# Kernel tuning notes

Measured on AMD Instinct MI355X. Metric: run time of the kernel, lower is better.

## Reference

```python
"""Two layers of a chunk-causal hybrid streaming-encoder trunk.

Each layer: h = RMSNorm_pre(x); one combined input projection of h feeds three parallel
token mixers (A: chunked gMLP spatial gating, B: multi-head latent attention with a
decoupled rotary key, C: RG-LRU recurrence after a width-4 causal depthwise conv), each
multiplied by its own SiLU gate path, projected to D_MODEL, merged by per-channel sigmoid
gates (also columns of the combined projection), passed through one output projection,
RMSNorm_post, and added to the residual.

Input  x: (BATCH, SEQ, D_MODEL) float32.  Output: (BATCH, SEQ, D_MODEL).
All per-layer parameters are stacked along a leading DEPTH axis.
"""
import math
import jax, jax.numpy as jnp
from jax import lax
import numpy as np


D_MODEL = 1024
BATCH = 8
SEQ = 2048
DEPTH = 2

CHUNK = 64
EPS = 1e-6

GM_WIDTH = 1024
GM_GROUPS = 4
GM_BLOCK = 128

MLA_HEADS = 8
MLA_NOPE = 128
MLA_ROPE = 64
MLA_VDIM = 128
MLA_QK_DIM = MLA_NOPE + MLA_ROPE
MLA_Q_RANK = 384
MLA_KV_RANK = 256
MLA_WIDTH = MLA_HEADS * MLA_VDIM
ROPE_THETA = 10000.0
Q_BLOCK = 128

LRU_WIDTH = 1280
LRU_BLOCKS = 16
LRU_BW = LRU_WIDTH // LRU_BLOCKS
LRU_C = 8.0
CONV_W = 4

IN_SIZES = (GM_WIDTH, GM_WIDTH, GM_WIDTH, MLA_Q_RANK, MLA_KV_RANK, MLA_ROPE, MLA_WIDTH,
            LRU_WIDTH, LRU_WIDTH, D_MODEL, D_MODEL, D_MODEL)
N_IN = sum(IN_SIZES)


def _split_points():
    return [int(s) for s in np.cumsum(IN_SIZES)[:-1]]


def rmsnorm(x, g):
    xf = x.astype(jnp.float32)
    y = xf * lax.rsqrt(jnp.mean(xf * xf, axis=-1, keepdims=True) + EPS)
    return (y * g.astype(jnp.float32)).astype(x.dtype)


def layernorm(x, g, b):
    xf = x.astype(jnp.float32)
    mu = jnp.mean(xf, axis=-1, keepdims=True)
    var = jnp.mean(jnp.square(xf - mu), axis=-1, keepdims=True)
    y = (xf - mu) * lax.rsqrt(var + EPS)
    return (y * g.astype(jnp.float32) + b.astype(jnp.float32)).astype(x.dtype)


def rope(t, cos, sin):
    half = t.shape[-1] // 2
    t1, t2 = t[..., :half], t[..., half:]
    return jnp.concatenate([t1 * cos - t2 * sin, t2 * cos + t1 * sin], axis=-1)


def gmlp_spatial(u, v, ln_g, ln_b, ws, bs):
    B, S, _ = v.shape
    v = layernorm(v, ln_g, ln_b)
    vb = v.reshape(B, S // GM_BLOCK, GM_BLOCK, GM_GROUPS, GM_WIDTH // GM_GROUPS)
    idx = jnp.arange(GM_BLOCK)
    mask = (idx[None, :] // CHUNK) <= (idx[:, None] // CHUNK)
    ws_m = jnp.where(mask[None], ws, jnp.zeros_like(ws))
    sv = jnp.einsum('gij,bnjgc->bnigc', ws_m, vb) + bs.T[None, None, :, :, None]
    return u * sv.reshape(B, S, GM_WIDTH)


def mla_attention(c_q, c_kv, k_rope_in, q_norm_g, w_uq, kv_norm_g, w_ukv):
    B, S, _ = c_q.shape
    H = MLA_HEADS
    q = (rmsnorm(c_q, q_norm_g) @ w_uq).reshape(B, S, H, MLA_QK_DIM)
    kv = (rmsnorm(c_kv, kv_norm_g) @ w_ukv).reshape(B, S, H, MLA_NOPE + MLA_VDIM)
    q_nope, q_rope = q[..., :MLA_NOPE], q[..., MLA_NOPE:]
    k_nope, v = kv[..., :MLA_NOPE], kv[..., MLA_NOPE:]

    pos = jnp.arange(S, dtype=jnp.float32)
    inv_freq = ROPE_THETA ** (-jnp.arange(0, MLA_ROPE, 2, dtype=jnp.float32) / MLA_ROPE)
    ang = pos[:, None] * inv_freq[None, :]
    cos = jnp.cos(ang).astype(q.dtype)
    sin = jnp.sin(ang).astype(q.dtype)
    q_rope = rope(q_rope, cos[None, :, None, :], sin[None, :, None, :])
    k_rope = rope(k_rope_in, cos[None], sin[None])

    q = jnp.concatenate([q_nope, q_rope], axis=-1)
    k = jnp.concatenate([k_nope, jnp.broadcast_to(k_rope[:, :, None, :], (B, S, H, MLA_ROPE))], axis=-1)
    scale = 1.0 / math.sqrt(MLA_QK_DIM)
    nb = S // Q_BLOCK
    qb = q.reshape(B, nb, Q_BLOCK, H, MLA_QK_DIM).transpose(1, 0, 2, 3, 4)
    key_chunk = jnp.arange(S) // CHUNK

    def one_block(args):
        qi, bi = args
        s = jnp.einsum('bqhd,bkhd->bhqk', qi, k).astype(jnp.float32) * scale
        q_chunk = (bi * Q_BLOCK + jnp.arange(Q_BLOCK)) // CHUNK
        mask = key_chunk[None, :] <= q_chunk[:, None]
        s = jnp.where(mask[None, None], s, -1e30)
        p = jax.nn.softmax(s, axis=-1).astype(v.dtype)
        return jnp.einsum('bhqk,bkhd->bqhd', p, v)

    o = lax.map(one_block, (qb, jnp.arange(nb)))
    return o.transpose(1, 0, 2, 3, 4).reshape(B, S, MLA_WIDTH)


def rg_lru(x_c, conv_w, conv_b, w_a, b_a, w_x, b_x, lam):
    B, S, C = x_c.shape
    xc = lax.conv_general_dilated(
        x_c, conv_w[:, None, :].astype(x_c.dtype), window_strides=(1,), padding=[(CONV_W - 1, 0)],
        dimension_numbers=('NWC', 'WIO', 'NWC'), feature_group_count=C) + conv_b
    xb = xc.reshape(B, S, LRU_BLOCKS, LRU_BW)
    r = jax.nn.sigmoid(jnp.einsum('bshi,hij->bshj', xb, w_a).reshape(B, S, C) + b_a)
    i = jax.nn.sigmoid(jnp.einsum('bshi,hij->bshj', xb, w_x).reshape(B, S, C) + b_x)
    rf = r.astype(jnp.float32)
    log_a = -LRU_C * rf * jax.nn.softplus(-lam.astype(jnp.float32))
    a = jnp.exp(log_a)
    mult = jnp.sqrt(jnp.maximum(1.0 - jnp.exp(2.0 * log_a), 0.0))
    bterm = mult * (i.astype(jnp.float32) * xc.astype(jnp.float32))

    def combine(e1, e2):
        a1, b1 = e1
        a2, b2 = e2
        return a1 * a2, a2 * b1 + b2

    _, h = lax.associative_scan(combine, (a, bterm), axis=1)
    return h.astype(x_c.dtype)


def setup_inputs(seed: int = 0) -> dict:
    key = jax.random.key(seed)
    ks = iter(jax.random.split(key, 32))
    L, D = DEPTH, D_MODEL

    def nrm(shape, scale):
        return jax.random.normal(next(ks), shape, jnp.float32) * scale

    def gain(shape):
        return 1.0 + nrm(shape, 0.02)

    a_init = jax.random.uniform(next(ks), (L, LRU_WIDTH), jnp.float32, 0.9, 0.999)
    s = a_init ** (1.0 / LRU_C)
    lam = jnp.log(s) - jnp.log1p(-s)

    return {
        "x": nrm((BATCH, SEQ, D), 1.0),
        "pre_norm_g": gain((L, D)),
        "w_in": nrm((L, D, N_IN), D ** -0.5),
        "gm_ln_g": gain((L, GM_WIDTH)),
        "gm_ln_b": nrm((L, GM_WIDTH), 0.02),
        "gm_ws": nrm((L, GM_GROUPS, GM_BLOCK, GM_BLOCK), GM_BLOCK ** -0.5),
        "gm_bs": 1.0 + nrm((L, GM_GROUPS, GM_BLOCK), 0.02),
        "mla_q_norm_g": gain((L, MLA_Q_RANK)),
        "mla_w_uq": nrm((L, MLA_Q_RANK, MLA_HEADS * MLA_QK_DIM), MLA_Q_RANK ** -0.5),
        "mla_kv_norm_g": gain((L, MLA_KV_RANK)),
        "mla_w_ukv": nrm((L, MLA_KV_RANK, MLA_HEADS * (MLA_NOPE + MLA_VDIM)), MLA_KV_RANK ** -0.5),
        "lru_conv_w": nrm((L, CONV_W, LRU_WIDTH), CONV_W ** -0.5),
        "lru_conv_b": nrm((L, LRU_WIDTH), 0.01),
        "lru_w_a": nrm((L, LRU_BLOCKS, LRU_BW, LRU_BW), LRU_BW ** -0.5),
        "lru_b_a": nrm((L, LRU_WIDTH), 0.01),
        "lru_w_x": nrm((L, LRU_BLOCKS, LRU_BW, LRU_BW), LRU_BW ** -0.5),
        "lru_b_x": nrm((L, LRU_WIDTH), 0.01),
        "lru_lambda": lam,
        "w_proj_a": nrm((L, GM_WIDTH, D), GM_WIDTH ** -0.5),
        "w_proj_b": nrm((L, MLA_WIDTH, D), MLA_WIDTH ** -0.5),
        "w_proj_c": nrm((L, LRU_WIDTH, D), LRU_WIDTH ** -0.5),
        "w_out": nrm((L, D, D), D ** -0.5),
        "post_norm_g": gain((L, D)),
    }


def reference(x, pre_norm_g, w_in, gm_ln_g, gm_ln_b, gm_ws, gm_bs, mla_q_norm_g, mla_w_uq,
              mla_kv_norm_g, mla_w_ukv, lru_conv_w, lru_conv_b, lru_w_a, lru_b_a, lru_w_x,
              lru_b_x, lru_lambda, w_proj_a, w_proj_b, w_proj_c, w_out, post_norm_g):
    cuts = _split_points()
    for l in range(DEPTH):
        h = rmsnorm(x, pre_norm_g[l])
        proj = h @ w_in[l]
        (u, v, z_a, c_q, c_kv, k_rope, z_b, x_c, z_c,
         g_a, g_b, g_c) = jnp.split(proj, cuts, axis=-1)

        y_a = gmlp_spatial(u, v, gm_ln_g[l], gm_ln_b[l], gm_ws[l], gm_bs[l]) * jax.nn.silu(z_a)
        y_b = mla_attention(c_q, c_kv, k_rope, mla_q_norm_g[l], mla_w_uq[l],
                            mla_kv_norm_g[l], mla_w_ukv[l]) * jax.nn.silu(z_b)
        y_c = rg_lru(x_c, lru_conv_w[l], lru_conv_b[l], lru_w_a[l], lru_b_a[l],
                     lru_w_x[l], lru_b_x[l], lru_lambda[l]) * jax.nn.silu(z_c)

        merged = (jax.nn.sigmoid(g_a) * (y_a @ w_proj_a[l])
                  + jax.nn.sigmoid(g_b) * (y_b @ w_proj_b[l])
                  + jax.nn.sigmoid(g_c) * (y_c @ w_proj_c[l]))
        x = x + rmsnorm(merged @ w_out[l], post_norm_g[l])
    return x
```

## Files before the change

### kernel.hip

```cpp
#define MK_PROBE 0
#include <hip/hip_runtime.h>
#include <cstdio>
#include <cstdint>

#define LAS __attribute__((address_space(3)))
#define GAS __attribute__((address_space(1)))
typedef unsigned short bf16_t;
typedef short bf16x8 __attribute__((ext_vector_type(8)));
typedef short s16x4 __attribute__((ext_vector_type(4)));
typedef float f32x2 __attribute__((ext_vector_type(2)));
typedef float f32x4 __attribute__((ext_vector_type(4)));
typedef float f32x16 __attribute__((ext_vector_type(16)));
typedef unsigned u32x2 __attribute__((ext_vector_type(2)));
typedef unsigned u32x4 __attribute__((ext_vector_type(4)));
typedef __bf16 bf16x2_t __attribute__((ext_vector_type(2)));

__device__ __forceinline__ unsigned pk_bf16(float lo, float hi) { f32x2 v = {lo, hi}; bf16x2_t b = __builtin_convertvector(v, bf16x2_t); return __builtin_bit_cast(unsigned, b); }
__device__ __forceinline__ float bf_lo(unsigned w) { return __uint_as_float(w << 16); }
__device__ __forceinline__ float bf_hi(unsigned w) { return __uint_as_float(w & 0xffff0000u); }
__device__ __forceinline__ float bf1(bf16_t h) { return __uint_as_float(((unsigned)h) << 16); }
__device__ __forceinline__ bf16_t f2bf(float f) { return (bf16_t)(pk_bf16(f, 0.f) & 0xffffu); }
__device__ __forceinline__ float fsigmoid(float x) { return __builtin_amdgcn_rcpf(1.f + __expf(-x)); }
__device__ __forceinline__ float fsilu(float x) { return x * __builtin_amdgcn_rcpf(1.f + __expf(-x)); }
template <int XM> __device__ __forceinline__ float sx(float v) { return __int_as_float(__builtin_amdgcn_ds_swizzle(__float_as_int(v), (XM << 10) | 0x1f)); }
__device__ __forceinline__ float xsum32(float v) { auto rr = __builtin_amdgcn_permlane32_swap(__float_as_uint(v), __float_as_uint(v), false, false); return __uint_as_float(rr[0]) + __uint_as_float(rr[1]); }
__device__ __forceinline__ float wave_sum(float v) { v += sx<1>(v); v += sx<2>(v); v += sx<4>(v); v += sx<8>(v); v += sx<16>(v); return xsum32(v); }
#define LDS_WAIT() asm volatile("s_waitcnt lgkmcnt(0)" ::: "memory")
#define VM_WAIT() asm volatile("s_waitcnt vmcnt(0)" ::: "memory")

namespace g8 {
constexpr int BM = 256, BK = 64, HALF = 128, HTB = HALF * BK * 2, STAGE_BYTES = 8 * HTB, NXCD = 8, WGM = 8;
__host__ __device__ __forceinline__ int lds_byte(int r, int c) { const int st = (r >> 4) * 2 + (c >> 5), rr = r & 15, cc = c & 31, ob = rr * 64 + cc * 2; return st * 1024 + (ob ^ (((ob >> 9) & 1) << 5)); }
__host__ __device__ __forceinline__ void stage_rc(int b, int& R, int& C) { const int st = b / 1024, sb = b % 1024, swz = sb ^ (((sb >> 9) & 1) << 5); R = (st >> 1) * 16 + swz / 64; C = (st & 1) * 32 + (swz % 64) / 2; }
__host__ __device__ __forceinline__ int perm32(int rho) { const int n = rho >> 4, i = rho & 15; return 8 * (i >> 2) + 4 * n + (i & 3); }

struct UnitD { const char* A; const char* B; int nt, pm, pn, kind; };
constexpr int KEEP_ACC = 0x100;

struct TileOrder {
    int nM, nN, nwg, G, c;
    __device__ void init(int nM_, int nN_, int G_, int c_) { nM = nM_; nN = nN_; nwg = nM * nN; G = G_; c = c_; }
    __device__ bool tile(int i, int& pm, int& pn) const {
        const long L = (long)i * G + c; if (L >= nwg) return false;
        int wgid = (int)L; { const int q = nwg / NXCD, r = nwg % NXCD, xcd = wgid % NXCD, off = wgid / NXCD; wgid = (xcd < r ? xcd * (q + 1) : r * (q + 1) + (xcd - r) * q) + off; }
        const int nig = WGM * nN, gid = wgid / nig, fm = gid * WGM, gsz = (nM - fm) < WGM ? (nM - fm) : WGM;
        pm = fm + ((wgid % nig) % gsz); pn = (wgid % nig) / gsz; return true;
    }
};

template <class Sched, class Epi>
__device__ __forceinline__ void gemm_stream(LAS unsigned char* lds, int tid_in, const unsigned lda, const unsigned ldb, const Sched& S, const Epi& E) {
    int tid_ = tid_in; asm volatile("" : "+v"(tid_));
    const int tid = tid_, wid = __builtin_amdgcn_readfirstlane(tid >> 6), lane = tid & 63, wr = wid >> 2, wc = wid & 3, fr = lane & 15, fq = lane >> 4;
    unsigned voffA[2], voffB[2];
#pragma unroll
    for (int i = 0; i < 2; ++i) { int R, C; stage_rc(tid * 16 + i * 8192, R, C); const int Rb = (R & ~31) + perm32(R & 31);
        voffA[i] = (unsigned)R * lda + (unsigned)C * 2u; voffB[i] = (unsigned)Rb * ldb + (unsigned)C * 2u; }
    const size_t kstep = (size_t)(BK * 2);
    const size_t hstepA = (size_t)HALF * lda, hstepB = (size_t)HALF * ldb;
    const unsigned ldsw = (unsigned)wid * 1024u;
    const int aoff = lds_byte(wr * 64 + fr, fq * 8), boff = lds_byte(wc * 32 + fr, fq * 8);
#define G8_SA(b, h) (((b) * 2 + (h)) * HTB)
#define G8_SB(b, h) ((4 + (b) * 2 + (h)) * HTB)
#define G8_STAGE(bufoff, gbase, voff) do { _Pragma("unroll") for (int _i = 0; _i < 2; ++_i) \
        __builtin_amdgcn_global_load_lds((const unsigned*)((const char*)(gbase) + (voff)[_i]), (LAS unsigned*)(lds + (bufoff) + ldsw + _i * 8192), 16, 0, 0); } while (0)
#define G8_LDA(dst, b, h) do { _Pragma("unroll") for (int m = 0; m < 4; ++m) _Pragma("unroll") for (int k = 0; k < 2; ++k) dst[m][k] = *(const LAS bf16x8*)(lds + G8_SA(b, h) + aoff + m * 2048 + k * 1024); } while (0)
#define G8_LDB(dst, b, h) do { _Pragma("unroll") for (int n = 0; n < 2; ++n) _Pragma("unroll") for (int k = 0; k < 2; ++k) dst[n][k] = *(const LAS bf16x8*)(lds + G8_SB(b, h) + boff + n * 2048 + k * 1024); } while (0)
#define G8_MMA(ai, bj, At, Bt) do { __builtin_amdgcn_s_setprio(1); _Pragma("unroll") for (int m = 0; m < 4; ++m) _Pragma("unroll") for (int n = 0; n < 2; ++n) _Pragma("unroll") for (int k = 0; k < 2; ++k) \
        acc[ai][bj][m][n] = __builtin_amdgcn_mfma_f32_16x16x32_bf16(Bt[n][k], At[m][k], acc[ai][bj][m][n], 0, 0, 0); __builtin_amdgcn_s_setprio(0); } while (0)
#define G8_WAIT_V(n) asm volatile("s_waitcnt vmcnt(" #n ")" ::: "memory")
#define G8_WAIT_L(n) asm volatile("s_waitcnt lgkmcnt(" #n ")" ::: "memory")
#define G8_BAR __builtin_amdgcn_s_barrier()
#define G8_SCHED __builtin_amdgcn_sched_barrier(0)
    UnitD cur, nxt; int ui = 0;
    if (!S.next(0, cur)) return;
    f32x4 acc[2][2][4][2];
#pragma unroll
    for (int a = 0; a < 2; ++a)
#pragma unroll
        for (int b = 0; b < 2; ++b)
#pragma unroll
            for (int m = 0; m < 4; ++m)
#pragma unroll
                for (int n = 0; n < 2; ++n) acc[a][b][m][n] = (f32x4){0.f, 0.f, 0.f, 0.f};
    bf16x8 At[4][2], B0[2][2], B1[2][2];
    const char* cA = cur.A; const char* cB = cur.B;
    G8_STAGE(G8_SB(0, 0), cB, voffB); G8_STAGE(G8_SB(0, 1), cB + hstepB, voffB); G8_STAGE(G8_SA(0, 0), cA, voffA); G8_STAGE(G8_SA(0, 1), cA + hstepA, voffA);
    if (wr == 1) G8_BAR;
    G8_WAIT_V(2); G8_BAR;
    G8_STAGE(G8_SB(1, 0), cB + kstep, voffB); G8_STAGE(G8_SA(1, 0), cA + kstep, voffA); G8_STAGE(G8_SB(1, 1), cB + hstepB + kstep, voffB);
    G8_WAIT_V(6); G8_BAR;
    for (;;) {
        const bool has_next = S.next(ui + 1, nxt);
        const char* nA = has_next ? nxt.A : cA; const char* nB = has_next ? nxt.B : cB;
        const int nt = cur.nt;
        for (int t = 0; t < nt; t += 2) {
            const bool last = (t == nt - 2);
            const char* a1 = cA + (size_t)(t + 1) * kstep;
            const char* a2 = last ? nA : cA + (size_t)(t + 2) * kstep; const char* b2 = last ? nB : cB + (size_t)(t + 2) * kstep;
            const char* a3 = a2 + kstep; const char* b3 = b2 + kstep;
            G8_LDB(B0, 0, 0); G8_LDB(B1, 0, 1); G8_SCHED; G8_LDA(At, 0, 0); G8_STAGE(G8_SA(1, 1), a1 + hstepA, voffA);
            G8_WAIT_V(8); G8_WAIT_L(0); G8_BAR; G8_MMA(0, 0, At, B0); G8_MMA(0, 1, At, B1); G8_BAR; G8_SCHED;
            G8_LDA(At, 0, 1); G8_STAGE(G8_SB(0, 0), b2, voffB); G8_STAGE(G8_SB(0, 1), b2 + hstepB, voffB); G8_STAGE(G8_SA(0, 0), a2, voffA);
            G8_WAIT_V(8); G8_WAIT_L(0); G8_BAR; G8_MMA(1, 0, At, B0); G8_MMA(1, 1, At, B1); G8_BAR; G8_SCHED;
            G8_LDB(B0, 1, 0); G8_LDB(B1, 1, 1); G8_SCHED; G8_LDA(At, 1, 0); G8_STAGE(G8_SA(0, 1), a2 + hstepA, voffA);
            G8_WAIT_V(8); G8_WAIT_L(0); G8_BAR; G8_MMA(0, 0, At, B0); G8_MMA(0, 1, At, B1); G8_BAR; G8_SCHED;
            G8_LDA(At, 1, 1); G8_STAGE(G8_SB(1, 0), b3, voffB); G8_STAGE(G8_SB(1, 1), b3 + hstepB, voffB); G8_STAGE(G8_SA(1, 0), a3, voffA);
            G8_WAIT_V(8); G8_WAIT_L(0); G8_BAR; G8_MMA(1, 0, At, B0); G8_MMA(1, 1, At, B1); G8_BAR; G8_SCHED;
        }
        if (wr == 0) G8_BAR;
        { UnitD eu = cur; int fr_ = fr, fq_ = fq; asm volatile("" : "+s"(eu.pm), "+s"(eu.pn), "+v"(fr_), "+v"(fq_)); E(acc, eu, wr, wc, fr_, fq_); }
        if (!has_next) break;
        if (!(cur.kind & KEEP_ACC)) {
#pragma unroll
            for (int a = 0; a < 2; ++a)
#pragma unroll
                for (int b = 0; b < 2; ++b)
#pragma unroll
                    for (int m = 0; m < 4; ++m)
#pragma unroll
                        for (int n = 0; n < 2; ++n) acc[a][b][m][n] = (f32x4){0.f, 0.f, 0.f, 0.f};
        }
        cur = nxt; cA = nA; cB = nB; ++ui;
        if (wr == 1) G8_BAR;
    }
    G8_WAIT_V(0);
    G8_BAR;
#undef G8_SA
#undef G8_SB
#undef G8_STAGE
#undef G8_LDA
#undef G8_LDB
#undef G8_MMA
#undef G8_WAIT_V
#undef G8_WAIT_L
#undef G8_BAR
#undef G8_SCHED
}
}

#define XB_TMO      128
#define XB_XCNT(j)  (256  + 64 * (j))
#define XB_XSUB(j)  (1280 + 64 * (j))
#define XB_XGEN(j)  (2304 + 64 * (j))
#define XB_TOP      3328
#define XB_TOPGEN   3392
#define XCD_BAR_WORDS 3456
#define XB_SPIN_CAP (1u << 18)
__device__ __forceinline__ unsigned xb_ld(unsigned* p)              { return __hip_atomic_load(p, __ATOMIC_RELAXED, __HIP_MEMORY_SCOPE_AGENT); }
__device__ __forceinline__ unsigned xb_add(unsigned* p, unsigned v) { return __hip_atomic_fetch_add(p, v, __ATOMIC_RELAXED, __HIP_MEMORY_SCOPE_AGENT); }
__device__ __forceinline__ unsigned xb_xcc_id() { return (unsigned)__builtin_amdgcn_s_getreg((3 << 11) | 20) & 0xFu; }
#define XB_SPIN(cond, bar) do { unsigned _sp = 0; while (cond) { __builtin_amdgcn_s_sleep(1); \
    if ((++_sp & 255u) == 0u) { if (xb_ld(&(bar)[XB_TMO])) break; if (_sp > XB_SPIN_CAP) { atomicAdd(&(bar)[XB_TMO], 1u); break; } } } } while (0)
struct XcdBarrier { unsigned* bar; unsigned x; volatile LAS unsigned* st; };
__device__ __forceinline__ XcdBarrier xcd_barrier_post(unsigned* bar, volatile LAS unsigned* st) {
    XcdBarrier b; b.bar = bar; b.x = xb_xcc_id(); b.st = st;
    if (threadIdx.x == 0) (void)xb_add(&bar[XB_XCNT(b.x)], 1u);
    return b;
}
__device__ __forceinline__ void xcd_barrier_complete(unsigned* bar, unsigned x, unsigned& nloc, unsigned& nx) {
    const unsigned G = gridDim.x * gridDim.y * gridDim.z;
    unsigned sum, cnt, mine, sp = 0u;
    for (;;) {
        sum = 0u; cnt = 0u; mine = 0u;
#pragma unroll
        for (unsigned j = 0; j < 16; ++j) { const unsigned c = xb_ld(&bar[XB_XCNT(j)]); sum += c; cnt += (c > 0u) ? 1u : 0u; mine = (j == x) ? c : mine; }
        if (sum == G) break;
        __builtin_amdgcn_s_sleep(1);
        if ((++sp & 255u) == 0u) { if (xb_ld(&bar[XB_TMO])) break; if (sp > XB_SPIN_CAP) { atomicAdd(&bar[XB_TMO], 1u); break; } }
    }
    nloc = mine > 0u ? mine : 1u; nx = cnt > 0u ? cnt : 1u;
}
__device__ __forceinline__ void xcd_barrier(const XcdBarrier& b) {
    asm volatile("s_waitcnt vmcnt(0)" ::: "memory");
    __syncthreads();
    if (threadIdx.x == 0) {
        unsigned* bar = b.bar;
        __builtin_amdgcn_s_waitcnt(0);
        unsigned nloc = b.st[0], nx = b.st[1];
        if (nloc == 0u) { xcd_barrier_complete(bar, b.x, nloc, nx); b.st[0] = nloc; b.st[1] = nx; }
        const unsigned old = xb_add(&bar[XB_XSUB(b.x)], 1u);
        const unsigned gen = old / nloc;
        if (old + 1u == (gen + 1u) * nloc) {
            __builtin_amdgcn_fence(__ATOMIC_RELEASE, "agent");
            asm volatile("s_waitcnt vmcnt(0)" ::: "memory");
            const unsigned og = xb_add(&bar[XB_TOP], 1u);
            const unsigned tg = og / nx;
            if (og + 1u == (tg + 1u) * nx) xb_add(&bar[XB_TOPGEN], 1u);
            else XB_SPIN(xb_ld(&bar[XB_TOPGEN]) == tg, bar);
            __builtin_amdgcn_fence(__ATOMIC_ACQUIRE, "agent");
            xb_add(&bar[XB_XGEN(b.x)], 1u);
            asm volatile("s_waitcnt vmcnt(0)" ::: "memory");
        } else {
            XB_SPIN(xb_ld(&bar[XB_XGEN(b.x)]) == gen, bar);
            __builtin_amdgcn_fence(__ATOMIC_ACQUIRE, "agent");
            asm volatile("s_waitcnt vmcnt(0)" ::: "memory");
        }
    }
    __syncthreads();
}
constexpr int T = 16384, DM = 1024, SEQ = 2048, NBATCH = 8, DEPTH = 2, N_IN = 10432;
constexpr int NWAVES = 8;
constexpr float EPS = 1e-6f;
constexpr size_t MiB = 1u << 20;
constexpr size_t WS_CTL = 0, CTL_ZERO_BYTES = 64 * 1024;
constexpr size_t WS_WB = 1 * MiB;
constexpr size_t WB_W1T = 0;
constexpr size_t WB_W2T = WB_W1T + (size_t)4352 * 1024 * 2;
constexpr size_t WB_WQT = WB_W2T + (size_t)6144 * 1024 * 2;
constexpr size_t WB_WKVT = WB_WQT + (size_t)1536 * 384 * 2;
constexpr size_t WB_WPT = WB_WKVT + (size_t)2048 * 384 * 2;
constexpr size_t WB_WOT = WB_WPT + (size_t)1024 * 3328 * 2;
constexpr size_t WB_END = WB_WOT + (size_t)1024 * 1024 * 2;
static_assert(WB_END <= 32 * MiB, "weights region");
constexpr size_t WS_H = 33 * MiB;
constexpr size_t WS_Y = 65 * MiB;
constexpr int YLD = 3328;
constexpr size_t WS_BIG = 169 * MiB;
constexpr size_t WS_MISC = WS_BIG;
constexpr size_t WS_XC = WS_MISC + 24 * MiB;
constexpr size_t WS_Q = WS_XC + 40 * MiB;
constexpr size_t WS_VV = WS_Q + 48 * MiB;
constexpr size_t WS_KR = WS_VV + 32 * MiB;
constexpr size_t WS_V1 = WS_BIG;
constexpr size_t WS_G = WS_V1 + 32 * MiB;
constexpr size_t WS_O = WS_BIG;
constexpr size_t WS_SMALL = 315 * MiB;
constexpr size_t WS_SLAB = WS_SMALL;
constexpr size_t WS_AGG = WS_SLAB + 1536 * 1024;
constexpr size_t WS_ROPE = WS_AGG + 2560 * 1024;
constexpr size_t WS_LW = WS_ROPE + 512 * 1024;
constexpr size_t WS_GMW = WS_LW + 480 * 1024;
constexpr size_t WS_LCT = WS_GMW + 128 * 1024;
constexpr size_t WS_END = WS_LCT + 64 * 1024;
static_assert(WS_KR + 2 * MiB <= WS_SMALL && WS_G + 96 * MiB <= WS_SMALL && WS_END <= 326 * MiB, "d_ws map");
constexpr int CW_BAR = 1024;
static_assert((CW_BAR + XCD_BAR_WORDS) * 4 <= (int)CTL_ZERO_BYTES, "ctl");
constexpr int RING_BYTES = 131072, MISC_OFF = RING_BYTES + 320, LDS_BYTES = 147456;

enum { I_X = 0, I_PRE_G, I_W_IN, I_GM_LN_G, I_GM_LN_B, I_GM_WS, I_GM_BS, I_QN_G, I_W_UQ, I_KVN_G, I_W_UKV, I_CONV_W, I_CONV_B, I_W_A, I_B_A, I_W_X, I_B_X, I_LAM,
       I_W_PA, I_W_PB, I_W_PC, I_W_OUT, I_POST_G, N_INPUTS };
struct Args { const float* in[N_INPUTS]; float* out; unsigned char* ws; int ph_lo, ph_hi, probe, pad; };

struct Frame { LAS unsigned char* lds; int wave, vcu, G; };
__device__ __forceinline__ int lane_id() { int l; asm volatile("v_mbcnt_lo_u32_b32 %0, -1, 0\n\tv_mbcnt_hi_u32_b32 %0, -1, %0" : "=v"(l)); return l; }

struct MapW1 { __device__ __forceinline__ int operator()(int j) const {
    if (j < 384) return 3072 + j; if (j < 640) return 3456 + (j - 384); if (j < 704) { const int jj = j - 640, g = jj >> 3, e = jj & 7; return 3712 + (e < 4 ? 4 * g + e : 32 + 4 * g + (e - 4)); } if (j < 768) return -1;
    if (j < 2048) return 4800 + (j - 768); if (j < 3328) return 6080 + (j - 2048); return 3776 + (j - 3328); } };
struct MapW2 { __device__ __forceinline__ int operator()(int j) const {
    if (j < 2048) { const int tl = j >> 8, lc = j & 255; return (lc < 128) ? (128 * tl + lc) : (2048 + 128 * tl + (lc - 128)); }
    if (j < 3072) return 1024 + (j - 2048); return 7360 + (j - 3072); } };
struct MapQ { __device__ __forceinline__ int operator()(int j) const {
    if (j < 1024) { const int hd = j >> 7, d = j & 127; return hd * 192 + d; }
    const int jj = j - 1024, hh = jj >> 6, w = jj & 63, g = w >> 3, e = w & 7; return hh * 192 + (e < 4 ? 128 + 4 * g + e : 160 + 4 * g + (e - 4)); } };
struct MapId { __device__ __forceinline__ int operator()(int j) const { return j; } };

template <class Map>
__device__ __forceinline__ void tr_item(const float* W, int ldw, int nkb  , bf16_t* WT, int ldt, const Map map, const float* kscale, LAS float* scr, int item, int lane) {
    const int kb = item % nkb, nb = item / nkb, k0 = 64 * kb, n0 = 32 * nb;
    const int nn = lane & 31; const int sc = map(n0 + nn);
#pragma unroll 8
    for (int i = 0; i < 32; ++i) { const int kk = 2 * i + (lane >> 5); float v = (sc >= 0) ? W[(size_t)(k0 + kk) * ldw + sc] : 0.f; if (kscale) v *= kscale[k0 + kk]; scr[kk * 33 + nn] = v; }
    LDS_WAIT(); asm volatile("" ::: "memory");
    const int c = lane & 7;
#pragma unroll
    for (int j = 0; j < 4; ++j) { const int n = (lane >> 3) + 8 * j; const LAS float* s = scr + (8 * c) * 33 + n;
        u32x4 o; o.x = pk_bf16(s[0 * 33], s[1 * 33]); o.y = pk_bf16(s[2 * 33], s[3 * 33]); o.z = pk_bf16(s[4 * 33], s[5 * 33]); o.w = pk_bf16(s[6 * 33], s[7 * 33]);
        *(u32x4*)(WT + (size_t)(n0 + n) * ldt + k0 + 8 * c) = o; }
    LDS_WAIT(); asm volatile("" ::: "memory");
}

__device__ __forceinline__ void convert_weights(const Frame& F, const Args& a, unsigned char* ws, int l) {
    const int lane = lane_id();
    LAS float* scr = (LAS float*)(F.lds + F.wave * 16384);
    const int gw = F.vcu * NWAVES + F.wave, NGW = F.G * NWAVES;
    unsigned char* wb = ws + WS_WB;
    constexpr int I1 = 16 * (4352 / 32), I2 = 16 * (6144 / 32), IQ = 6 * (1536 / 32), IKV = 4 * (2048 / 32), IPA = 16 * 32, IPB = 16 * 32, IPC = 20 * 32, IO = 16 * 32;
    constexpr int NITEMS = I1 + I2 + IQ + IKV + IPA + IPB + IPC + IO;
    const float* w_in = a.in[I_W_IN] + (size_t)l * 1024 * N_IN;
    for (int it = gw; it < NITEMS; it += NGW) {
        int r = it;
        if (r < I1) { tr_item(w_in, N_IN, 16, (bf16_t*)(wb + WB_W1T), 1024, MapW1(), nullptr, scr, r, lane); continue; } r -= I1;
        if (r < I2) { tr_item(w_in, N_IN, 16, (bf16_t*)(wb + WB_W2T), 1024, MapW2(), nullptr, scr, r, lane); continue; } r -= I2;
        if (r < IQ) { tr_item(a.in[I_W_UQ] + (size_t)l * 384 * 1536, 1536, 6, (bf16_t*)(wb + WB_WQT), 384, MapQ(), a.in[I_QN_G] + l * 384, scr, r, lane); continue; } r -= IQ;
        if (r < IKV) { tr_item(a.in[I_W_UKV] + (size_t)l * 256 * 2048, 2048, 4, (bf16_t*)(wb + WB_WKVT), 384, MapId(), a.in[I_KVN_G] + l * 256, scr, r, lane); continue; } r -= IKV;
        if (r < IPA) { tr_item(a.in[I_W_PA] + (size_t)l * 1024 * 1024, 1024, 16, (bf16_t*)(wb + WB_WPT), 3328, MapId(), nullptr, scr, r, lane); continue; } r -= IPA;
        if (r < IPB) { tr_item(a.in[I_W_PB] + (size_t)l * 1024 * 1024, 1024, 16, (bf16_t*)(wb + WB_WPT) + 1024, 3328, MapId(), nullptr, scr, r, lane); continue; } r -= IPB;
        if (r < IPC) { tr_item(a.in[I_W_PC] + (size_t)l * 1280 * 1024, 1024, 20, (bf16_t*)(wb + WB_WPT) + 2048, 3328, MapId(), nullptr, scr, r, lane); continue; } r -= IPC;
        tr_item(a.in[I_W_OUT] + (size_t)l * 1024 * 1024, 1024, 16, (bf16_t*)(wb + WB_WOT), 1024, MapId(), nullptr, scr, r, lane);
    }
    const int gt = (F.vcu * NWAVES + F.wave) * 64 + lane, NGT = F.G * NWAVES * 64;
    bf16_t* lwa = (bf16_t*)(ws + WS_LW); bf16_t* lwx = lwa + 16 * 80 * 96;
    const float* w_a = a.in[I_W_A] + (size_t)l * 16 * 80 * 80; const float* w_x = a.in[I_W_X] + (size_t)l * 16 * 80 * 80;
    for (int i = gt; i < 16 * 80 * 96; i += NGT) { const int k = i % 96, j = (i / 96) % 80, blk = i / (96 * 80);
        const float va = (k < 80) ? w_a[((size_t)blk * 80 + k) * 80 + j] : 0.f, vx = (k < 80) ? w_x[((size_t)blk * 80 + k) * 80 + j] : 0.f;
        lwa[i] = f2bf(va); lwx[i] = f2bf(vx); }
    { float* lct = (float*)(ws + WS_LCT); const float* cw = a.in[I_CONV_W] + (size_t)l * 4 * 1280;
      for (int c = gt; c < 1280; c += NGT) { f32x4 v0 = {cw[c], cw[1280 + c], cw[2560 + c], cw[3840 + c]};
          f32x4 v1 = {a.in[I_CONV_B][l * 1280 + c], a.in[I_B_A][l * 1280 + c], a.in[I_B_X][l * 1280 + c], -8.f * log1pf(expf(-a.in[I_LAM][l * 1280 + c]))};
          *(f32x4*)(lct + c * 8) = v0; *(f32x4*)(lct + c * 8 + 4) = v1; } }
    bf16_t* gmw = (bf16_t*)(ws + WS_GMW); const float* gws = a.in[I_GM_WS] + (size_t)l * 4 * 128 * 128;
    for (int i = gt; i < 4 * 128 * 128; i += NGT) { const int j = i & 127, ii = (i >> 7) & 127; gmw[i] = f2bf(((j >> 6) <= (ii >> 6)) ? gws[i] : 0.f); }
}
__device__ __forceinline__ void rope_table(const Frame& F, unsigned char* ws) {
    const int gt = (F.vcu * NWAVES + F.wave) * 64 + lane_id(), NGT = F.G * NWAVES * 64;
    float* cs = (float*)(ws + WS_ROPE); float* sn = cs + 2048 * 32;
    for (int i = gt; i < 2048 * 32; i += NGT) { const int s = i >> 5, fi = i & 31; const float inv_freq = powf(10000.f, -(float)(2 * fi) / 64.f); const float ang = (float)s * inv_freq;
        cs[i] = cosf(ang); sn[i] = sinf(ang); }
}
__device__ __forceinline__ void norm_rows(const Frame& F, const bool nostore, const float* xin, const float* o, const float* g_post, float* xout, const float* g_pre, bf16_t* h) {
    const int gw = F.vcu * NWAVES + F.wave, NGW = F.G * NWAVES; const int lane = lane_id();
    for (int m = gw; m < T; m += NGW) {
        const f32x4* xr = (const f32x4*)(xin + (size_t)m * DM) + lane;
        f32x4 v[4];
#pragma unroll
        for (int j = 0; j < 4; ++j) v[j] = xr[64 * j];
        if (o) {
            const f32x4* orow = (const f32x4*)(o + (size_t)m * DM) + lane; f32x4 ov[4]; float s = 0.f;
#pragma unroll
            for (int j = 0; j < 4; ++j) { ov[j] = orow[64 * j]; s += (ov[j].x * ov[j].x + ov[j].y * ov[j].y) + (ov[j].z * ov[j].z + ov[j].w * ov[j].w); }
            const float r = rsqrtf(wave_sum(s) * (1.f / DM) + EPS);
            f32x4* xo = (f32x4*)(xout + (size_t)m * DM) + lane;
#pragma unroll
            for (int j = 0; j < 4; ++j) { const f32x4 gp = *((const f32x4*)g_post + lane + 64 * j); v[j] = v[j] + ov[j] * r * gp; if (!nostore) xo[64 * j] = v[j]; }
        }
        if (g_pre) {
            float s = 0.f;
#pragma unroll
            for (int j = 0; j < 4; ++j) s += (v[j].x * v[j].x + v[j].y * v[j].y) + (v[j].z * v[j].z + v[j].w * v[j].w);
            const float r = rsqrtf(wave_sum(s) * (1.f / DM) + EPS);
            u32x2* ho = (u32x2*)(h + (size_t)m * DM) + lane;
#pragma unroll
            for (int j = 0; j < 4; ++j) { const f32x4 gp = *((const f32x4*)g_pre + lane + 64 * j); const f32x4 y = v[j] * r * gp; u32x2 w; w.x = pk_bf16(y.x, y.y); w.y = pk_bf16(y.z, y.w); if (!nostore) ho[64 * j] = w; }
        }
    }
}
using g8::UnitD;
constexpr float QSCALE = 0.07216878364870322f * 1.4426950408889634f;

struct SchedA {
    g8::TileOrder ord; const char* A; const char* B;
    __device__ __forceinline__ bool next(int i, UnitD& u) const { int pm, pn; if (!ord.tile(i, pm, pn)) return false;
        u.A = A + (size_t)pm * 256 * 2048; u.B = B + (size_t)pn * 256 * 2048; u.nt = 16; u.pm = pm; u.pn = pn; u.kind = 0; return true; }
};
struct EpiA {
    bf16_t* misc; bf16_t* xc; bf16_t* y; float* slab; bf16_t* kr; const float* cs; const float* sn;
    __device__ __forceinline__ void operator()(f32x4 (&acc)[2][2][4][2], const UnitD& u, int wr, int wc, int fr, int fq) const {
        const int pn = u.pn, rowp = wr * 64 + fr, lc = wc * 32 + 8 * fq;
        bf16_t* dst; int ld; bool act;
        if (pn < 3) { dst = misc + 256 * pn; ld = 768; act = false; }
        else if (pn < 8) { dst = xc + 256 * (pn - 3); ld = 1280; act = false; }
        else if (pn < 13) { dst = y + 2048 + 256 * (pn - 8); ld = YLD; act = true; }
        else { dst = y + 1024 + 256 * (pn - 13); ld = YLD; act = true; }
#pragma unroll
        for (int ai = 0; ai < 2; ++ai)
#pragma unroll
            for (int m = 0; m < 4; ++m) { const int rp = rowp + ai * 128 + m * 16; bf16_t* p = dst + ((size_t)u.pm * 256 + rp) * ld + lc;
#pragma unroll
                for (int bj = 0; bj < 2; ++bj) { f32x4 v0 = acc[ai][bj][m][0], v1 = acc[ai][bj][m][1];
                    if (pn == 2 && bj == 1) { if (wc < 2) { const int g = 4 * wc + fq; const size_t r = (size_t)u.pm * 256 + rp; const int pos = (int)(r & 2047);
                            const f32x4 c4 = *(const f32x4*)(cs + pos * 32 + 4 * g), s4 = *(const f32x4*)(sn + pos * 32 + 4 * g);
                            const f32x4 o1 = v0 * c4 - v1 * s4, o2 = v1 * c4 + v0 * s4; bf16_t* kp = kr + r * 64 + 4 * g;
                            u32x2 w1, w2; w1.x = pk_bf16(o1.x, o1.y); w1.y = pk_bf16(o1.z, o1.w); w2.x = pk_bf16(o2.x, o2.y); w2.y = pk_bf16(o2.z, o2.w);
                            *(u32x2*)kp = w1; *(u32x2*)(kp + 32) = w2; }
                        continue; }
                    if (pn < 3) { float ss = (v0.x * v0.x + v0.y * v0.y) + (v0.z * v0.z + v0.w * v0.w) + (v1.x * v1.x + v1.y * v1.y) + (v1.z * v1.z + v1.w * v1.w);
                        ss += sx<16>(ss); ss = xsum32(ss);
                        if (fq == 0) slab[(((size_t)u.pm * 6 + pn * 2 + bj) * 4 + wc) * 256 + rp] = ss; }
                    if (act) { v0.x = fsilu(v0.x); v0.y = fsilu(v0.y); v0.z = fsilu(v0.z); v0.w = fsilu(v0.w); v1.x = fsilu(v1.x); v1.y = fsilu(v1.y); v1.z = fsilu(v1.z); v1.w = fsilu(v1.w); }
                    u32x4 w; w.x = pk_bf16(v0.x, v0.y); w.y = pk_bf16(v0.z, v0.w); w.z = pk_bf16(v1.x, v1.y); w.w = pk_bf16(v1.z, v1.w);
                    *(u32x4*)(p + bj * 128) = w; } }
    }
};

struct SchedQKV {
    g8::TileOrder ord; const char* misc; const char* wq; const char* wkv;
    __device__ __forceinline__ bool next(int i, UnitD& u) const { int pm, pn; if (!ord.tile(i, pm, pn)) return false;
        u.pm = pm; u.pn = pn; u.kind = 0;
        if (pn < 6) { u.A = misc + (size_t)pm * 256 * 1536; u.B = wq + (size_t)pn * 256 * 768; u.nt = 6; }
        else { u.A = misc + (size_t)pm * 256 * 1536 + 384 * 2; u.B = wkv + (size_t)(pn - 6) * 256 * 768; u.nt = 4; }
        return true; }
};
struct EpiQKV {
    bf16_t* q; bf16_t* y; bf16_t* vv; const float* slab; const float* cs; const float* sn;
    __device__ __forceinline__ void operator()(f32x4 (&acc)[2][2][4][2], const UnitD& u, int wr, int wc, int fr, int fq) const {
        const int pn = u.pn, rowp = wr * 64 + fr, lc = wc * 32 + 8 * fq; const bool isq = pn < 6;
#pragma unroll
        for (int ai = 0; ai < 2; ++ai)
#pragma unroll
            for (int m = 0; m < 4; ++m) { const int rp = rowp + ai * 128 + m * 16; const size_t r = (size_t)u.pm * 256 + rp;
                float s = 0.f; const float* sl = slab + (size_t)u.pm * 6 * 4 * 256 + rp;
                if (isq) {
#pragma unroll
                    for (int e = 0; e < 3; ++e) { const int j = fq * 3 + e; s += sl[(size_t)((j >> 2) * 4 + (j & 3)) * 256]; }
                } else {
#pragma unroll
                    for (int e = 0; e < 2; ++e) { const int j = fq * 2 + e; s += sl[(size_t)((3 + (j >> 2)) * 4 + (j & 3)) * 256]; }
                }
                s += sx<16>(s); s = xsum32(s);
                float rs = rsqrtf(s * (isq ? (1.f / 384.f) : (1.f / 256.f)) + EPS); if (isq) rs *= QSCALE;
#pragma unroll
                for (int bj = 0; bj < 2; ++bj) { f32x4 v0 = acc[ai][bj][m][0] * rs, v1 = acc[ai][bj][m][1] * rs;
                    if (pn < 4) { const int j0 = 256 * pn + 128 * bj + lc; bf16_t* p = q + r * 1536 + (j0 >> 7) * 192 + (j0 & 127);
                        u32x4 w; w.x = pk_bf16(v0.x, v0.y); w.y = pk_bf16(v0.z, v0.w); w.z = pk_bf16(v1.x, v1.y); w.w = pk_bf16(v1.z, v1.w); *(u32x4*)p = w; }
                    else if (pn < 6) { const int jj = 256 * (pn - 4) + 128 * bj + lc, hh = jj >> 6, g = (jj & 63) >> 3; const int pos = (int)(r & 2047);
                        const f32x4 c4 = *(const f32x4*)(cs + pos * 32 + 4 * g), s4 = *(const f32x4*)(sn + pos * 32 + 4 * g);
                        const f32x4 o1 = v0 * c4 - v1 * s4, o2 = v1 * c4 + v0 * s4; bf16_t* p = q + r * 1536 + hh * 192 + 128 + 4 * g;
                        u32x2 w1, w2; w1.x = pk_bf16(o1.x, o1.y); w1.y = pk_bf16(o1.z, o1.w); w2.x = pk_bf16(o2.x, o2.y); w2.y = pk_bf16(o2.z, o2.w);
                        *(u32x2*)p = w1; *(u32x2*)(p + 32) = w2; }
                    else { const int hd = pn - 6; bf16_t* p = (bj == 0) ? (y + r * YLD + hd * 128 + lc) : (vv + r * 1024 + hd * 128 + lc);
                        u32x4 w; w.x = pk_bf16(v0.x, v0.y); w.y = pk_bf16(v0.z, v0.w); w.z = pk_bf16(v1.x, v1.y); w.w = pk_bf16(v1.z, v1.w); *(u32x4*)p = w; } } }
    }
};

struct SchedD {
    g8::TileOrder ord; const char* A; const char* B;
    __device__ __forceinline__ bool next(int i, UnitD& u) const { int pm, pn; if (!ord.tile(i, pm, pn)) return false;
        u.A = A + (size_t)pm * 256 * 2048; u.B = B + (size_t)pn * 256 * 2048; u.nt = 16; u.pm = pm; u.pn = pn; u.kind = 0; return true; }
};
struct EpiD {
    bf16_t* y; bf16_t* v1; bf16_t* g; float* vslab;
    __device__ __forceinline__ void operator()(f32x4 (&acc)[2][2][4][2], const UnitD& u, int wr, int wc, int fr, int fq) const {
        const int pn = u.pn, rowp = wr * 64 + fr, lc = wc * 32 + 8 * fq;
#pragma unroll
        for (int ai = 0; ai < 2; ++ai)
#pragma unroll
            for (int m = 0; m < 4; ++m) { const size_t r = (size_t)u.pm * 256 + rowp + ai * 128 + m * 16;
                if (pn < 8) { const f32x4 u0 = acc[ai][0][m][0], u1 = acc[ai][0][m][1], z0 = acc[ai][1][m][0], z1 = acc[ai][1][m][1];
                    u32x4 w; w.x = pk_bf16(u0.x * fsilu(z0.x), u0.y * fsilu(z0.y)); w.y = pk_bf16(u0.z * fsilu(z0.z), u0.w * fsilu(z0.w));
                    w.z = pk_bf16(u1.x * fsilu(z1.x), u1.y * fsilu(z1.y)); w.w = pk_bf16(u1.z * fsilu(z1.z), u1.w * fsilu(z1.w));
                    *(u32x4*)(y + r * YLD + 128 * pn + lc) = w; }
                else {
#pragma unroll
                    for (int bj = 0; bj < 2; ++bj) { f32x4 v0 = acc[ai][bj][m][0], v1_ = acc[ai][bj][m][1]; bf16_t* p;
                        if (pn < 12) { p = v1 + r * 1024 + 256 * (pn - 8) + 128 * bj + lc;
                            float s1 = (v0.x + v0.y) + (v0.z + v0.w) + (v1_.x + v1_.y) + (v1_.z + v1_.w);
                            float s2 = (v0.x * v0.x + v0.y * v0.y) + (v0.z * v0.z + v0.w * v0.w) + (v1_.x * v1_.x + v1_.y * v1_.y) + (v1_.z * v1_.z + v1_.w * v1_.w);
                            s1 += sx<16>(s1); s1 = xsum32(s1); s2 += sx<16>(s2); s2 = xsum32(s2);
                            if (fq == 0) *(f32x2*)(vslab + r * 64 + (((pn - 8) * 2 + bj) * 4 + wc) * 2) = (f32x2){s1, s2}; }
                        else { p = g + r * 3072 + 256 * (pn - 12) + 128 * bj + lc;
                            v0.x = fsigmoid(v0.x); v0.y = fsigmoid(v0.y); v0.z = fsigmoid(v0.z); v0.w = fsigmoid(v0.w); v1_.x = fsigmoid(v1_.x); v1_.y = fsigmoid(v1_.y); v1_.z = fsigmoid(v1_.z); v1_.w = fsigmoid(v1_.w); }
                        u32x4 w; w.x = pk_bf16(v0.x, v0.y); w.y = pk_bf16(v0.z, v0.w); w.z = pk_bf16(v1_.x, v1_.y); w.w = pk_bf16(v1_.z, v1_.w); *(u32x4*)p = w; } } }
    }
};

struct SchedF {
    g8::TileOrder ord; const char* A; const char* B;
    __device__ __forceinline__ bool next(int i, UnitD& u) const { if (i >= 3) return false; int pm, pn; if (!ord.tile(0, pm, pn)) return false;
        const size_t ko = (i == 0) ? 0 : (i == 1 ? 1024 * 2 : 2048 * 2);
        u.A = A + (size_t)pm * 256 * (YLD * 2) + ko; u.B = B + (size_t)pn * 256 * (YLD * 2) + ko; u.nt = (i == 2) ? 20 : 16; u.pm = pm; u.pn = pn; u.kind = (i < 2) ? (i | g8::KEEP_ACC) : i; return true; }
};
struct EpiF {
    const bf16_t* g; bf16_t* merged;
    __device__ __forceinline__ void operator()(f32x4 (&acc)[2][2][4][2], const UnitD& u, int wr, int wc, int fr, int fq) const {
        const int seg = u.kind & 3, rowp = wr * 64 + fr, lc = wc * 32 + 8 * fq;
#pragma unroll
        for (int ai = 0; ai < 2; ++ai)
#pragma unroll
            for (int m = 0; m < 4; ++m) { const size_t r = (size_t)u.pm * 256 + rowp + ai * 128 + m * 16;
#pragma unroll
                for (int bj = 0; bj < 2; ++bj) { const int col = 256 * u.pn + 128 * bj + lc; const bf16_t* gp = g + r * 3072 + seg * 1024 + col;
                    const u32x4 a = *(const u32x4*)gp; f32x4 f0, f1;
                    f0.x = bf_lo(a.x); f0.y = bf_hi(a.x); f0.z = bf_lo(a.y); f0.w = bf_hi(a.y); f1.x = bf_lo(a.z); f1.y = bf_hi(a.z); f1.z = bf_lo(a.w); f1.w = bf_hi(a.w);
                    if (seg < 2) { const u32x4 b = *(const u32x4*)(gp + 1024);
                        f0.x *= __builtin_amdgcn_rcpf(bf_lo(b.x)); f0.y *= __builtin_amdgcn_rcpf(bf_hi(b.x)); f0.z *= __builtin_amdgcn_rcpf(bf_lo(b.y)); f0.w *= __builtin_amdgcn_rcpf(bf_hi(b.y));
                        f1.x *= __builtin_amdgcn_rcpf(bf_lo(b.z)); f1.y *= __builtin_amdgcn_rcpf(bf_hi(b.z)); f1.z *= __builtin_amdgcn_rcpf(bf_lo(b.w)); f1.w *= __builtin_amdgcn_rcpf(bf_hi(b.w));
                        acc[ai][bj][m][0] *= f0; acc[ai][bj][m][1] *= f1; }
                    else { const f32x4 v0 = acc[ai][bj][m][0] * f0, v1 = acc[ai][bj][m][1] * f1;
                        u32x4 w; w.x = pk_bf16(v0.x, v0.y); w.y = pk_bf16(v0.z, v0.w); w.z = pk_bf16(v1.x, v1.y); w.w = pk_bf16(v1.z, v1.w);
                        *(u32x4*)(merged + r * 1024 + col) = w; } } }
    }
};

struct SchedG {
    g8::TileOrder ord; const char* A; const char* B;
    __device__ __forceinline__ bool next(int i, UnitD& u) const { int pm, pn; if (!ord.tile(i, pm, pn)) return false;
        u.A = A + (size_t)pm * 256 * 2048; u.B = B + (size_t)pn * 256 * 2048; u.nt = 16; u.pm = pm; u.pn = pn; u.kind = 0; return true; }
};
struct EpiG {
    float* o;
    __device__ __forceinline__ void operator()(f32x4 (&acc)[2][2][4][2], const UnitD& u, int wr, int wc, int fr, int fq) const {
        const int rowp = wr * 64 + fr, lc = wc * 32 + 8 * fq;
#pragma unroll
        for (int ai = 0; ai < 2; ++ai)
#pragma unroll
            for (int m = 0; m < 4; ++m) { float* p = o + ((size_t)u.pm * 256 + rowp + ai * 128 + m * 16) * 1024 + 256 * u.pn + lc;
#pragma unroll
                for (int bj = 0; bj < 2; ++bj) { *(f32x4*)(p + bj * 128) = acc[ai][bj][m][0]; *(f32x4*)(p + bj * 128 + 4) = acc[ai][bj][m][1]; } }
    }
};
typedef float f32x2v __attribute__((ext_vector_type(2)));

constexpr int LRU_HIN_OFF = RING_BYTES + 1024;
template <int PASS>
__device__ __forceinline__ void lru_item(const Frame& F, const Args& a, const unsigned char* ws, const bool nostore, int l, int item, const bf16_t* xcb, bf16_t* y, float* agg) {
    const int b = item >> 5, k = item & 31; const size_t r0 = (size_t)b * SEQ + (size_t)k * 64;
    int lane_ = lane_id(); asm volatile("" : "+v"(lane_));
    const int lane = lane_, cl = lane & 15, kg = lane >> 4;
    LAS unsigned char* xt = F.lds + F.wave * 16384;
    const bf16_t* lwa = (const bf16_t*)(ws + WS_LW); const bf16_t* lwx = lwa + 16 * 80 * 96;
    const float* lct = (const float*)(ws + WS_LCT);
    LAS float* hin_l = (LAS float*)(F.lds + LRU_HIN_OFF);
    if (PASS == 2) {
        for (int c = F.wave * 64 + lane; c < 1280; c += 512) { const float* ag = agg + ((size_t)b * 32 * 1280 + c) * 2; float h = 0.f;
#pragma unroll 8
            for (int j = 0; j < k; ++j) { const f32x2v ab = *(const f32x2v*)(ag + (size_t)j * 2560); h = ab.x * h + ab.y; }
            hin_l[c] = h; }
        LDS_WAIT(); __syncthreads();
    }
#pragma unroll 1
    for (int bi = 0; bi < 2; ++bi) {
        const int blk = 2 * F.wave + bi;
        {
            u32x4 xch[11]; int ln = lane; asm volatile("" : "+v"(ln));
            const bf16_t* xbase = xcb + (r0 - 3) * 1280 + blk * 80;
#pragma unroll
            for (int i = 0; i < 11; ++i) { const int idx = ln + 64 * i; const int row = idx / 10, ch = idx - row * 10; xch[i] = (u32x4){0u, 0u, 0u, 0u};
                if (idx < 670 && !(k == 0 && row < 3)) xch[i] = *(const u32x4*)(xbase + (unsigned)(row * 1280 + ch * 8)); }
#pragma unroll
            for (int i = 0; i < 11; ++i) { const int idx = ln + 64 * i; const int row = idx / 10, ch = idx - row * 10; if (idx < 670) *(LAS u32x4*)(xt + row * 208 + ch * 16) = xch[i]; }
            LAS u32x4* z = (LAS u32x4*)(xt + (lane + 3) * 208 + 160); z[0] = (u32x4){0u, 0u, 0u, 0u}; z[1] = (u32x4){0u, 0u, 0u, 0u};
        }
        LDS_WAIT(); asm volatile("" ::: "memory");
#pragma unroll
        for (int ct = 0; ct < 5; ++ct) { const int c = blk * 80 + 16 * ct + cl; const f32x4 cw = *(const f32x4*)(lct + c * 8); const float cb = lct[c * 8 + 4];
            float xv[4][7];
#pragma unroll
            for (int rt = 0; rt < 4; ++rt)
#pragma unroll
                for (int j = 0; j < 7; ++j) xv[rt][j] = bf1(*(const LAS bf16_t*)(xt + (16 * rt + 4 * kg + j) * 208 + (16 * ct + cl) * 2));
            asm volatile("" ::: "memory");
#pragma unroll
            for (int rt = 0; rt < 4; ++rt)
#pragma unroll
                for (int e = 0; e < 4; ++e) { const float v = cb + cw.x * xv[rt][e] + cw.y * xv[rt][e + 1] + cw.z * xv[rt][e + 2] + cw.w * xv[rt][e + 3];
                    *(LAS bf16_t*)(xt + (16 * rt + 4 * kg + e + 3) * 208 + (16 * ct + cl) * 2) = f2bf(v); }
            asm volatile("" ::: "memory"); }
        LDS_WAIT(); asm volatile("" ::: "memory");
        bf16x8 af[4][3];
#pragma unroll
        for (int rt = 0; rt < 4; ++rt)
#pragma unroll
            for (int ks = 0; ks < 3; ++ks) af[rt][ks] = *(const LAS bf16x8*)(xt + (16 * rt + cl + 3) * 208 + (32 * ks + 8 * kg) * 2);
        bf16x8 wA[2][3], wX[2][3];
#pragma unroll
        for (int ks = 0; ks < 3; ++ks) { const size_t wo = ((size_t)blk * 80 + cl) * 96 + 32 * ks + 8 * kg; wA[0][ks] = *(const bf16x8*)(lwa + wo); wX[0][ks] = *(const bf16x8*)(lwx + wo); }
#pragma unroll
        for (int ct = 0; ct < 5; ++ct) { const int c = blk * 80 + 16 * ct + cl; const int cur = ct & 1;
            if (ct + 1 < 5) {
#pragma unroll
                for (int ks = 0; ks < 3; ++ks) { const size_t wo = ((size_t)blk * 80 + 16 * (ct + 1) + cl) * 96 + 32 * ks + 8 * kg; wA[cur ^ 1][ks] = *(const bf16x8*)(lwa + wo); wX[cur ^ 1][ks] = *(const bf16x8*)(lwx + wo); } }
            const f32x4 c1 = *(const f32x4*)(lct + c * 8 + 4); const float ba_c = c1.y, bx_c = c1.z, sp8 = c1.w;
            float zv[4][4];
            if (PASS == 2) {
#pragma unroll
                for (int rt = 0; rt < 4; ++rt)
#pragma unroll
                    for (int e = 0; e < 4; ++e) zv[rt][e] = bf1(y[(r0 + 16 * rt + 4 * kg + e) * YLD + 2048 + c]); }
            f32x4 ra[4], rx[4];
#pragma unroll
            for (int rt = 0; rt < 4; ++rt) { ra[rt] = (f32x4){0.f, 0.f, 0.f, 0.f}; rx[rt] = (f32x4){0.f, 0.f, 0.f, 0.f}; }
#pragma unroll
            for (int ks = 0; ks < 3; ++ks)
#pragma unroll
                for (int rt = 0; rt < 4; ++rt) { ra[rt] = __builtin_amdgcn_mfma_f32_16x16x32_bf16(af[rt][ks], wA[cur][ks], ra[rt], 0, 0, 0); rx[rt] = __builtin_amdgcn_mfma_f32_16x16x32_bf16(af[rt][ks], wX[cur][ks], rx[rt], 0, 0, 0); }
            float hin = (PASS == 2) ? hin_l[c] : 0.f; float totA = 1.f, totB = 0.f;
#pragma unroll
            for (int rt = 0; rt < 4; ++rt) { float av[4], bv[4];
#pragma unroll
                for (int e = 0; e < 4; ++e) { const float r = fsigmoid(ra[rt][e] + ba_c), ig = fsigmoid(rx[rt][e] + bx_c);
                    const float aa = __expf(sp8 * r); const float mult = sqrtf(fmaxf(1.f - aa * aa, 0.f));
                    const float xcv = bf1(*(const LAS bf16_t*)(xt + (16 * rt + 4 * kg + e + 3) * 208 + (16 * ct + cl) * 2));
                    av[e] = aa; bv[e] = mult * ig * xcv; }
                float sA = av[0], sB = bv[0];
#pragma unroll
                for (int e = 1; e < 4; ++e) { sB = av[e] * sB + bv[e]; sA *= av[e]; }
                float iA = sA, iB = sB;
                { const float pA = __shfl(iA, lane - 16), pB = __shfl(iB, lane - 16); if (kg >= 1) { iB = iA * pB + iB; iA = iA * pA; } }
                { const float pA = __shfl(iA, lane - 32), pB = __shfl(iB, lane - 32); if (kg >= 2) { iB = iA * pB + iB; iA = iA * pA; } }
                const float tA = __shfl(iA, 48 + cl), tB = __shfl(iB, 48 + cl);
                if (PASS == 1) { totB = tA * totB + tB; totA *= tA; }
                else {
                    float eA = __shfl(iA, lane - 16), eB = __shfl(iB, lane - 16); if (kg == 0) { eA = 1.f; eB = 0.f; }
                    float h = eA * hin + eB;
                    bf16_t* yp = y + (r0 + 16 * rt + 4 * kg) * YLD + 2048 + c;
#pragma unroll
                    for (int e = 0; e < 4; ++e) { h = av[e] * h + bv[e]; if (!nostore) yp[(size_t)e * YLD] = f2bf(h * zv[rt][e]); }
                    hin = tA * hin + tB;
                }
            }
            if (PASS == 1) { if (kg == 0) *(f32x2v*)(agg + (((size_t)b * 32 + k) * 1280 + c) * 2) = (f32x2v){totA, totB}; }
        }
        LDS_WAIT(); asm volatile("" ::: "memory");
    }
    if (PASS == 2) __syncthreads();
}

__device__ __forceinline__ void phaseB_extra(const Frame& F, const Args& a, const unsigned char* ws, int l, const bf16_t* misc, bf16_t* kr, const bf16_t* xc, float* agg, const float* cs, const float* sn) {
    for (int item = F.vcu; item < NBATCH * 32; item += F.G) lru_item<1>(F, a, ws, false, l, item, xc, nullptr, agg);
}

namespace att {
constexpr int SHM_V = 64 * 128 * 2, SHM_K = 64 * 192 * 2, OFF_K = 2 * SHM_V, OFF_WS = OFF_K + 2 * SHM_K, LDS_TOTAL = OFF_WS + 8 * 64 * 4;
constexpr float THR = 8.f;
constexpr float NEGBIG = -1e30f;
constexpr int KVBLK_ = 64;
#define ATT_SBAR() __builtin_amdgcn_sched_barrier(0)
__device__ __forceinline__ int crow(int r, int hi) { return (r & 3) + 8 * (r >> 2) + 4 * hi; }
__device__ __forceinline__ int koff(int row, int sub, int chunk) { return sub * 8192 + row * 128 + ((chunk ^ ((row >> 1) & 7)) << 4); }
__device__ __forceinline__ void partialSM(f32x16& p0, f32x16& p1, float& m_reg, float& alpha) {
    float pmax = p0[0];
#pragma unroll
    for (int r = 1; r < 16; ++r) pmax = fmaxf(pmax, p0[r]);
#pragma unroll
    for (int r = 0; r < 16; ++r) pmax = fmaxf(pmax, p1[r]);
    { auto rr = __builtin_amdgcn_permlane32_swap(__float_as_uint(pmax), __float_as_uint(pmax), false, false); pmax = fmaxf(__uint_as_float(rr[0]), __uint_as_float(rr[1])); }
    float mn;
    if (__builtin_expect(__all(pmax - m_reg <= THR), 1)) { mn = m_reg; alpha = 1.f; }
    else { mn = fmaxf(m_reg, pmax); alpha = __builtin_amdgcn_exp2f(m_reg - mn); m_reg = mn; }
#pragma unroll
    for (int r = 0; r < 16; ++r) p0[r] = __builtin_amdgcn_exp2f(p0[r] - mn);
#pragma unroll
    for (int r = 0; r < 16; ++r) p1[r] = p1[r] - mn;
}
__device__ __forceinline__ void finishSM(f32x16& p0, f32x16& p1, float alpha, float& l_reg, bf16x8& pa0, bf16x8& pa1, bf16x8& pa2, bf16x8& pa3) {
#pragma unroll
    for (int r = 0; r < 16; ++r) p1[r] = __builtin_amdgcn_exp2f(p1[r]);
    float ps = 0.f;
#pragma unroll
    for (int r = 0; r < 16; ++r) ps += p0[r];
#pragma unroll
    for (int r = 0; r < 16; ++r) ps += p1[r];
    { auto rr = __builtin_amdgcn_permlane32_swap(__float_as_uint(ps), __float_as_uint(ps), false, false); ps = __uint_as_float(rr[0]) + __uint_as_float(rr[1]); }
    l_reg = l_reg * alpha + ps;
#define ATT_PK4(P, BASE, OUT) do { unsigned a0 = pk_bf16(P[BASE + 0], P[BASE + 1]), a1 = pk_bf16(P[BASE + 2], P[BASE + 3]);   \
    unsigned b0 = pk_bf16(P[BASE + 4], P[BASE + 5]), b1 = pk_bf16(P[BASE + 6], P[BASE + 7]);                              \
    auto r0 = __builtin_amdgcn_permlane32_swap(a0, b0, false, false); auto r1 = __builtin_amdgcn_permlane32_swap(a1, b1, false, false); \
    u32x4 w = {r0[0], r1[0], r0[1], r1[1]}; OUT = __builtin_bit_cast(bf16x8, w); } while (0)
    ATT_PK4(p0, 0, pa0); ATT_PK4(p0, 8, pa1); ATT_PK4(p1, 0, pa2); ATT_PK4(p1, 8, pa3);
#undef ATT_PK4
}
__device__ __forceinline__ void qkt(f32x16& p0, f32x16& p1, const LAS unsigned char* Ks, const bf16x8* qr, int r32, int hi) {
    p0 = f32x16{}; p1 = f32x16{};
#pragma unroll
    for (int d0 = 0; d0 < 12; ++d0) { const int sub = d0 >> 2, chunk = (d0 & 3) * 2 + hi;
        const bf16x8 b0 = *(const LAS bf16x8*)(Ks + koff(r32, sub, chunk));
        const bf16x8 b1 = *(const LAS bf16x8*)(Ks + koff(32 + r32, sub, chunk));
        p0 = __builtin_amdgcn_mfma_f32_32x32x16_bf16(b0, qr[d0], p0, 0, 0, 0);
        p1 = __builtin_amdgcn_mfma_f32_32x32x16_bf16(b1, qr[d0], p1, 0, 0, 0);
        if ((d0 & 3) == 3) ATT_SBAR(); }
}
__device__ __forceinline__ int v_st(int k, int c) { const int kk = (k & ~0xC) | ((k & 4) << 1) | ((k & 8) >> 1); return ((kk >> 3) * 4 + (c >> 5)) * 512 + ((kk & 7) * 32 + (c & 31)) * 2; }
__device__ __forceinline__ int v_rd_base(int lane) { return ((lane & 3) << 3) | (((lane >> 2) & 3) << 6) | (((lane >> 4) & 1) << 5) | (((lane >> 5) & 1) << 8); }
constexpr int v_rd_off(int d0, int ks, int half) { return d0 * 512 + ks * 4096 + half * 2048; }
template <int OFF> __device__ __forceinline__ s16x4 tr_read(int vb) { s16x4 r; asm volatile("ds_read_b64_tr_b16 %0, %1 offset:%2" : "=&v"(r) : "v"(vb), "i"(OFF) : "memory"); return r; }
template <int D0> __device__ __forceinline__ void pv_one(f32x16& od, int vb, bf16x8 pa0, bf16x8 pa1, bf16x8 pa2, bf16x8 pa3) {
    const s16x4 l0 = tr_read<v_rd_off(D0, 0, 0)>(vb), h0 = tr_read<v_rd_off(D0, 0, 1)>(vb), l1 = tr_read<v_rd_off(D0, 1, 0)>(vb), h1 = tr_read<v_rd_off(D0, 1, 1)>(vb);
    const s16x4 l2 = tr_read<v_rd_off(D0, 2, 0)>(vb), h2 = tr_read<v_rd_off(D0, 2, 1)>(vb), l3 = tr_read<v_rd_off(D0, 3, 0)>(vb), h3 = tr_read<v_rd_off(D0, 3, 1)>(vb);
    asm volatile("s_waitcnt lgkmcnt(0)" ::: "memory"); ATT_SBAR();
#define ATT_PK(L, H) (bf16x8){L[0], L[1], L[2], L[3], H[0], H[1], H[2], H[3]}
    od = __builtin_amdgcn_mfma_f32_32x32x16_bf16(pa0, ATT_PK(l0, h0), od, 0, 0, 0);
    od = __builtin_amdgcn_mfma_f32_32x32x16_bf16(pa1, ATT_PK(l1, h1), od, 0, 0, 0);
    od = __builtin_amdgcn_mfma_f32_32x32x16_bf16(pa2, ATT_PK(l2, h2), od, 0, 0, 0);
    od = __builtin_amdgcn_mfma_f32_32x32x16_bf16(pa3, ATT_PK(l3, h3), od, 0, 0, 0);
#undef ATT_PK
}
__device__ __forceinline__ void pv_d0(f32x16* o, int vb, bf16x8 pa0, bf16x8 pa1, bf16x8 pa2, bf16x8 pa3) {
    pv_one<0>(o[0], vb, pa0, pa1, pa2, pa3); pv_one<1>(o[1], vb, pa0, pa1, pa2, pa3); pv_one<2>(o[2], vb, pa0, pa1, pa2, pa3); pv_one<3>(o[3], vb, pa0, pa1, pa2, pa3);
}

__device__ __forceinline__ void unit(const Frame& F, const bool nostore, int b, int hd, int qb, const bf16_t* __restrict__ Q, bf16_t* Y, const bf16_t* __restrict__ VV, const bf16_t* __restrict__ KR) {
    int tid_ = F.wave * 64 + lane_id(); asm volatile("" : "+v"(tid_));
    const int tid = tid_, wid = F.wave, lane = tid & 63, r32 = lane & 31, hi = lane >> 5;
    LAS unsigned char* lds = F.lds;
    LAS unsigned char* V_lds = lds; LAS unsigned char* K_lds = lds + OFF_K;
    LAS float* wsf = (LAS float*)(lds + OFF_WS) + wid * 64; LAS float* li_l = wsf; LAS float* al_l = wsf + 32;
    const size_t rowbase = (size_t)b * SEQ; const int q0 = qb * 256; const int qc = 4 * qb + (wid >> 1); const int NT = 4 * qb + 4;
    float m_reg = NEGBIG, l_reg = 0.f; f32x16 o[4] = {}; bf16x8 qr[12];
    { const bf16_t* Qw = Q + (rowbase + q0 + wid * 32 + r32) * 1536 + hd * 192 + hi * 8;
#pragma unroll
      for (int d0 = 0; d0 < 12; ++d0) qr[d0] = *(const bf16x8*)(Qw + d0 * 16); }
    const bf16_t* Kn = Y + rowbase * YLD + hd * 128; const bf16_t* Vh = VV + rowbase * 1024 + hd * 128; const bf16_t* Kr = KR + rowbase * 64;
    const int sr = tid >> 4, sc = (tid & 15) * 8; const int vst0 = v_st(sr, sc), vst1 = v_st(32 + sr, sc);
    const int kst0 = koff(sr, sc >> 6, (sc & 63) >> 3), kst1 = koff(32 + sr, sc >> 6, (sc & 63) >> 3), kst2 = koff(tid >> 3, 2, tid & 7);
    const int vb0 = (int)(uintptr_t)V_lds + v_rd_base(lane);
    bf16x8 vs0, vs1, ks0, ks1, ks2;
#define ATT_SLOAD(k0) do { vs0 = *(const bf16x8*)(Vh + (size_t)((k0) + sr) * 1024 + sc); vs1 = *(const bf16x8*)(Vh + (size_t)((k0) + 32 + sr) * 1024 + sc); \
    ks0 = *(const bf16x8*)(Kn + (size_t)((k0) + sr) * YLD + sc); ks1 = *(const bf16x8*)(Kn + (size_t)((k0) + 32 + sr) * YLD + sc); \
    ks2 = *(const bf16x8*)(Kr + (size_t)((k0) + (tid >> 3)) * 64 + (tid & 7) * 8); } while (0)
#define ATT_SWRITE(bf) do { *(LAS bf16x8*)(V_lds + (bf) * SHM_V + vst0) = vs0; *(LAS bf16x8*)(V_lds + (bf) * SHM_V + vst1) = vs1; \
    *(LAS bf16x8*)(K_lds + (bf) * SHM_K + kst0) = ks0; *(LAS bf16x8*)(K_lds + (bf) * SHM_K + kst1) = ks1; *(LAS bf16x8*)(K_lds + (bf) * SHM_K + kst2) = ks2; } while (0)
#define ATT_RESC(al) do { if (__any((al) < 1.f)) { if (hi == 0) al_l[r32] = (al); asm volatile("s_waitcnt lgkmcnt(0)" ::: "memory"); \
    _Pragma("unroll") for (int d = 0; d < 4; ++d) _Pragma("unroll") for (int r = 0; r < 16; ++r) o[d][r] *= al_l[crow(r, hi)]; } } while (0)
#define ATT_QKT(P0, P1, bf, jt) do { if ((jt) <= qc) qkt(P0, P1, K_lds + (bf) * SHM_K, qr, r32, hi); else { _Pragma("unroll") for (int r = 0; r < 16; ++r) { P0[r] = NEGBIG; P1[r] = NEGBIG; } } } while (0)
    f32x16 pA0, pA1, pB0, pB1; float alA, alB; bf16x8 pa0, pa1, pa2, pa3;
    ATT_SLOAD(0); asm volatile("s_waitcnt vmcnt(0)" ::: "memory"); ATT_SWRITE(0); __syncthreads();
    ATT_QKT(pA0, pA1, 0, 0); partialSM(pA0, pA1, m_reg, alA);
    ATT_SLOAD(KVBLK_); asm volatile("s_waitcnt vmcnt(0)" ::: "memory"); ATT_SWRITE(1); __syncthreads();
    for (int j = 1; j + 1 < NT; j += 2) {
        ATT_SBAR(); ATT_QKT(pB0, pB1, 1, j);
        finishSM(pA0, pA1, alA, l_reg, pa0, pa1, pa2, pa3); ATT_SBAR();
        ATT_SLOAD((j + 1) * KVBLK_); ATT_SBAR();
        pv_d0(o, vb0, pa0, pa1, pa2, pa3); partialSM(pB0, pB1, m_reg, alB);
        __syncthreads(); asm volatile("s_waitcnt vmcnt(0)" ::: "memory"); ATT_SWRITE(0);
        ATT_RESC(alB); __syncthreads();
        ATT_SBAR(); ATT_QKT(pA0, pA1, 0, j + 1);
        finishSM(pB0, pB1, alB, l_reg, pa0, pa1, pa2, pa3); ATT_SBAR();
        ATT_SLOAD((j + 2) * KVBLK_); ATT_SBAR();
        pv_d0(o, vb0 + SHM_V, pa0, pa1, pa2, pa3); partialSM(pA0, pA1, m_reg, alA);
        __syncthreads(); asm volatile("s_waitcnt vmcnt(0)" ::: "memory"); ATT_SWRITE(1);
        ATT_RESC(alA); __syncthreads();
    }
    ATT_SBAR(); ATT_QKT(pB0, pB1, 1, NT - 1);
    finishSM(pA0, pA1, alA, l_reg, pa0, pa1, pa2, pa3); ATT_SBAR();
    pv_d0(o, vb0, pa0, pa1, pa2, pa3); partialSM(pB0, pB1, m_reg, alB);
    __syncthreads(); ATT_RESC(alB);
    finishSM(pB0, pB1, alB, l_reg, pa0, pa1, pa2, pa3); ATT_SBAR();
    pv_d0(o, vb0 + SHM_V, pa0, pa1, pa2, pa3);
    if (hi == 0) li_l[r32] = l_reg; asm volatile("s_waitcnt lgkmcnt(0)" ::: "memory");
    float rli[16];
#pragma unroll
    for (int r = 0; r < 16; ++r) rli[r] = __builtin_amdgcn_rcpf(li_l[crow(r, hi)]);
    bf16_t* Ow = Y + (rowbase + q0 + wid * 32) * YLD + 1024 + hd * 128;
    int hi2 = hi, r32b = r32; asm volatile("" : "+v"(hi2), "+v"(r32b));
    const unsigned eoff = (unsigned)(4 * hi2 * YLD + r32b);
#pragma unroll
    for (int r = 0; r < 16; ++r) { const unsigned ro = eoff + (unsigned)(((r & 3) + 8 * (r >> 2)) * YLD);
#pragma unroll
        for (int d0 = 0; d0 < 4; ++d0) { bf16_t* p = Ow + (ro + d0 * 32); const bf16_t ov = f2bf(o[d0][r] * rli[r] * bf1(*p)); if (!nostore) *p = ov; } }
    __syncthreads();
#undef ATT_SLOAD
#undef ATT_SWRITE
#undef ATT_RESC
#undef ATT_QKT
}
}

__device__ __forceinline__ void phaseC_att(const Frame& F, const bool nostore, const bf16_t* q, bf16_t* y, const bf16_t* vv, const bf16_t* kr) {
    for (int v = F.vcu; v < 256; v += F.G) { const int bh = v >> 2, s = v & 3;
        att::unit(F, nostore, bh >> 3, bh & 7, 7 - s, q, y, vv, kr);
        att::unit(F, nostore, bh >> 3, bh & 7, s, q, y, vv, kr); }
}
__device__ __forceinline__ void phaseC_lru(const Frame& F, const Args& a, const unsigned char* ws, const bool nostore, int l, bf16_t* y, const bf16_t* xc, const float* agg) {
    for (int item = F.vcu; item < NBATCH * 32; item += F.G) lru_item<2>(F, a, ws, nostore, l, item, xc, y, const_cast<float*>(agg));
}

__device__ __forceinline__ void gmlp_item(const Frame& F, const Args& a, const unsigned char* ws, const bool nostore, int l, int item, const bf16_t* v1, bf16_t* y, const float* vslab) {
    const int nb = item >> 2, g = item & 3; const size_t t0 = (size_t)nb * 128;
    int lane_ = lane_id(); asm volatile("" : "+v"(lane_));
    const int lane = lane_, w = F.wave, cl = lane & 15, kg = lane >> 4;
    LAS f32x2v* stat = (LAS f32x2v*)F.lds; LAS unsigned char* vnT = F.lds + 1024;
    { float pv[16];
#pragma unroll
      for (int i = 0; i < 16; ++i) pv[i] = vslab[(t0 + 16 * w + i) * 64 + lane];
#pragma unroll
      for (int i = 0; i < 16; ++i) { float v = pv[i]; v += sx<2>(v); v += sx<4>(v); v += sx<8>(v); v += sx<16>(v); v = xsum32(v);
          const float o = sx<1>(v);
          const float mu = v * (1.f / 1024.f); const float var = fmaxf(o * (1.f / 1024.f) - mu * mu, 0.f);
          if (lane == 0) stat[16 * w + i] = (f32x2v){mu, rsqrtf(var + EPS)}; } }
    LDS_WAIT(); __syncthreads();
    { const f32x2v st0 = stat[2 * lane], st1 = stat[2 * lane + 1];
      const float* lg = a.in[I_GM_LN_G] + l * 1024 + g * 256; const float* lb = a.in[I_GM_LN_B] + l * 1024 + g * 256;
      u32x4 xa[4], xb[4];
#pragma unroll
      for (int i = 0; i < 4; ++i) { const int c8 = 4 * w + i; xa[i] = *(const u32x4*)(v1 + (t0 + 2 * lane) * 1024 + g * 256 + c8 * 8); xb[i] = *(const u32x4*)(v1 + (t0 + 2 * lane + 1) * 1024 + g * 256 + c8 * 8); }
#pragma unroll
      for (int i = 0; i < 4; ++i) { const int c8 = 4 * w + i;
          const f32x4 g0 = *(const f32x4*)(lg + c8 * 8), g1 = *(const f32x4*)(lg + c8 * 8 + 4), b0 = *(const f32x4*)(lb + c8 * 8), b1 = *(const f32x4*)(lb + c8 * 8 + 4);
          const float ga[8] = {g0.x, g0.y, g0.z, g0.w, g1.x, g1.y, g1.z, g1.w}, be[8] = {b0.x, b0.y, b0.z, b0.w, b1.x, b1.y, b1.z, b1.w};
          const unsigned wa[4] = {xa[i].x, xa[i].y, xa[i].z, xa[i].w}, wb[4] = {xb[i].x, xb[i].y, xb[i].z, xb[i].w};
#pragma unroll
          for (int e = 0; e < 8; ++e) {
              const float fa = (e & 1) ? bf_hi(wa[e >> 1]) : bf_lo(wa[e >> 1]), fb = (e & 1) ? bf_hi(wb[e >> 1]) : bf_lo(wb[e >> 1]);
              const float na = (fa - st0.x) * st0.y * ga[e] + be[e], nbv = (fb - st1.x) * st1.y * ga[e] + be[e];
              *(LAS unsigned*)(vnT + (c8 * 8 + e) * 272 + lane * 4) = pk_bf16(na, nbv); } } }
    const bf16_t* gmw = (const bf16_t*)(ws + WS_GMW) + (size_t)g * 128 * 128;
    const float* bs = a.in[I_GM_BS] + l * 512 + g * 128;
    bf16_t* ybase = y + t0 * YLD + g * 256 + 16 * (2 * w) + 4 * kg;
    u32x2 pa[8][2]; float bsv[8];
#pragma unroll
    for (int ct = 0; ct < 8; ++ct) { bsv[ct] = bs[16 * ct + cl];
#pragma unroll
        for (int r = 0; r < 2; ++r) pa[ct][r] = *(const u32x2*)(ybase + (unsigned)((16 * ct + cl) * YLD + 16 * r)); }
    bf16x8 wf[2][4];
#pragma unroll
    for (int ks = 0; ks < 2; ++ks) wf[0][ks] = *(const bf16x8*)(gmw + (size_t)cl * 128 + 32 * ks + 8 * kg);
    LDS_WAIT(); __syncthreads();
    bf16x8 af[2][4];
#pragma unroll
    for (int r = 0; r < 2; ++r)
#pragma unroll
        for (int ks = 0; ks < 4; ++ks) af[r][ks] = *(const LAS bf16x8*)(vnT + (16 * (2 * w + r) + cl) * 272 + (32 * ks + 8 * kg) * 2);
#pragma unroll
    for (int ct = 0; ct < 8; ++ct) { const int cur = ct & 1;
        if (ct + 1 < 8) {
#pragma unroll
            for (int ks = 0; ks < 4; ++ks) if (ks < ((ct + 1 < 4) ? 2 : 4)) wf[cur ^ 1][ks] = *(const bf16x8*)(gmw + (size_t)(16 * (ct + 1) + cl) * 128 + 32 * ks + 8 * kg); }
        f32x4 acc[2] = {(f32x4){0.f, 0.f, 0.f, 0.f}, (f32x4){0.f, 0.f, 0.f, 0.f}};
#pragma unroll
        for (int ks = 0; ks < 4; ++ks) if (ks < ((ct < 4) ? 2 : 4)) {
            acc[0] = __builtin_amdgcn_mfma_f32_16x16x32_bf16(af[0][ks], wf[cur][ks], acc[0], 0, 0, 0); acc[1] = __builtin_amdgcn_mfma_f32_16x16x32_bf16(af[1][ks], wf[cur][ks], acc[1], 0, 0, 0); }
#pragma unroll
        for (int r = 0; r < 2; ++r) { u32x2 o; const u32x2 p_ = pa[ct][r];
            o.x = pk_bf16(bf_lo(p_.x) * (acc[r][0] + bsv[ct]), bf_hi(p_.x) * (acc[r][1] + bsv[ct])); o.y = pk_bf16(bf_lo(p_.y) * (acc[r][2] + bsv[ct]), bf_hi(p_.y) * (acc[r][3] + bsv[ct]));
            if (!nostore) *(u32x2*)(ybase + (unsigned)((16 * ct + cl) * YLD + 16 * r)) = o; }
    }
    __syncthreads();
}
__device__ __forceinline__ void phaseE(const Frame& F, const Args& a, const unsigned char* ws, const bool nostore, int l, const bf16_t* v1, bf16_t* y, const float* vslab) {
    for (int item = F.vcu; item < 512; item += F.G) gmlp_item(F, a, ws, nostore, l, item, v1, y, vslab);
}
constexpr int N_PHASES = 1 + 8 * DEPTH;
#ifndef MK_MAX_PHASE
#define MK_MAX_PHASE N_PHASES
#endif

__global__ void __launch_bounds__(NWAVES * 64, 2) mk_fwd(Args args) {
    extern __shared__ __attribute__((aligned(16))) unsigned char lds_raw[];
    Frame F;
    F.lds = (LAS unsigned char*)lds_raw;
    F.wave = __builtin_amdgcn_readfirstlane((int)threadIdx.x >> 6);
    F.G = gridDim.x; { const int bx = blockIdx.x; F.vcu = (F.G % 8 == 0) ? (bx % 8) * (F.G / 8) + bx / 8 : bx; }
    volatile LAS unsigned* MISCW = (volatile LAS unsigned*)(F.lds + MISC_OFF);
    for (int u = threadIdx.x; u < (LDS_BYTES - RING_BYTES) / 4; u += NWAVES * 64) ((LAS unsigned*)(F.lds + RING_BYTES))[u] = 0u;
    __syncthreads();
    unsigned* ctl = (unsigned*)(args.ws + WS_CTL);
    const int lo = args.ph_lo, hi = args.ph_hi, probe = args.probe;
    const bool multi = (hi - lo) > 1;
    XcdBarrier bar; bar.bar = ctl + CW_BAR; bar.x = 0; bar.st = nullptr;
    if (multi) bar = xcd_barrier_post(ctl + CW_BAR, MISCW + 8);
#define IN(k) (lo <= (k) && (k) < hi)
#define SEAM(k) do { if (IN((k) + 1)) { xcd_barrier(bar); if (probe & 256) xcd_barrier(bar); } } while (0)
#define xcd_barrier_if(c, b) do { if (c) xcd_barrier(b); } while (0)

typedef const __attribute__((address_space(4))) Args* KArgP;
#define PHASE_PTRS \
    KArgP kp = (KArgP)__builtin_amdgcn_kernarg_segment_ptr(); asm volatile("" : "+s"(kp)); Args la; \
    _Pragma("unroll") for (int i_ = 0; i_ < N_INPUTS; ++i_) la.in[i_] = kp->in[i_]; la.out = kp->out; la.ws = kp->ws; la.ph_lo = 0; la.ph_hi = 0; \
    unsigned char* ws = la.ws; asm volatile("" : "+s"(ws)); Frame Fp = F; int bid = (int)blockIdx.x; asm volatile("" : "+s"(Fp.wave), "+s"(Fp.vcu), "+s"(Fp.G), "+s"(bid)); (void)bid; \
    bf16_t* Hb = (bf16_t*)(ws + WS_H); bf16_t* Yb = (bf16_t*)(ws + WS_Y); \
    bf16_t* MISCb = (bf16_t*)(ws + WS_MISC); bf16_t* XCb = (bf16_t*)(ws + WS_XC); bf16_t* Qb = (bf16_t*)(ws + WS_Q); bf16_t* VVb = (bf16_t*)(ws + WS_VV); bf16_t* KRb = (bf16_t*)(ws + WS_KR); \
    bf16_t* V1b = (bf16_t*)(ws + WS_V1); bf16_t* Gb = (bf16_t*)(ws + WS_G); float* Ob = (float*)(ws + WS_O); \
    float* SLAB = (float*)(ws + WS_SLAB); float* AGG = (float*)(ws + WS_AGG); const float* CS = (const float*)(ws + WS_ROPE); const float* SN = CS + 2048 * 32; \
    const unsigned char* wb = ws + WS_WB; (void)Hb; (void)Yb; (void)MISCb; (void)XCb; (void)Qb; (void)VVb; (void)KRb; (void)V1b; (void)Gb; (void)Ob; (void)SLAB; (void)AGG; (void)CS; (void)SN; (void)wb;
    if (IN(0)) {
#pragma nounroll
        for (int rep = (probe & 512) ? 0 : 1; rep < 2; ++rep) { PHASE_PTRS
        convert_weights(Fp, la, ws, 0);
        rope_table(Fp, ws);
        norm_rows(Fp, false, la.in[I_X], nullptr, nullptr, nullptr, la.in[I_PRE_G], Hb);
        if (rep == 0) xcd_barrier_if(multi, bar);
        }
        SEAM(0);
    }
#pragma nounroll
    for (int l = 0; l < DEPTH; ++l) {
        const int pb = 1 + 8 * l;
        if (IN(pb + 0)) {
#pragma nounroll
            for (int rep = ((probe >> ((pb + 0 - 1) & 7)) & 1) ? 0 : 1; rep < 2; ++rep) {
            const bool nostore = (rep == 0); (void)nostore;
            PHASE_PTRS
            SchedA S; S.ord.init(64, 17, Fp.G, bid); S.A = (const char*)Hb; S.B = (const char*)(wb + WB_W1T);
            EpiA E{MISCb, XCb, Yb, SLAB, KRb, CS, SN};
            g8::gemm_stream(Fp.lds, Fp.wave * 64 + lane_id(), 2048u, 2048u, S, E);
            if (rep == 0) xcd_barrier_if(multi, bar);
            }
            SEAM(pb + 0);
        }
        if (IN(pb + 1)) {
#pragma nounroll
            for (int rep = ((probe >> ((pb + 1 - 1) & 7)) & 1) ? 0 : 1; rep < 2; ++rep) {
            const bool nostore = (rep == 0); (void)nostore;
            PHASE_PTRS
            SchedQKV S; S.ord.init(64, 14, Fp.G, bid); S.misc = (const char*)MISCb; S.wq = (const char*)(wb + WB_WQT); S.wkv = (const char*)(wb + WB_WKVT);
            EpiQKV E{Qb, Yb, VVb, SLAB, CS, SN};
            g8::gemm_stream(Fp.lds, Fp.wave * 64 + lane_id(), 1536u, 768u, S, E);
            if (probe & 1024) { xcd_barrier_if(multi, bar); g8::gemm_stream(Fp.lds, Fp.wave * 64 + lane_id(), 1536u, 768u, S, E); }
            phaseB_extra(Fp, la, ws, l, MISCb, KRb, XCb, AGG, CS, SN);
            if (probe & 2048) { xcd_barrier_if(multi, bar); phaseB_extra(Fp, la, ws, l, MISCb, KRb, XCb, AGG, CS, SN); }
            if (rep == 0) xcd_barrier_if(multi, bar);
            }
            SEAM(pb + 1);
        }
        if (IN(pb + 2)) {
#pragma nounroll
            for (int rep = ((probe >> ((pb + 2 - 1) & 7)) & 1) ? 0 : 1; rep < 2; ++rep) {
            const bool nostore = (rep == 0); (void)nostore;
            PHASE_PTRS
            if (probe & 4096) { phaseC_att(Fp, true, Qb, Yb, VVb, KRb); xcd_barrier_if(multi, bar); }
            if (probe & 8192) { phaseC_lru(Fp, la, ws, true, l, Yb, XCb, AGG); xcd_barrier_if(multi, bar); }
            phaseC_att(Fp, nostore, Qb, Yb, VVb, KRb);
            phaseC_lru(Fp, la, ws, nostore, l, Yb, XCb, AGG);
            if (rep == 0) xcd_barrier_if(multi, bar);
            }
            SEAM(pb + 2);
        }
        if (IN(pb + 3)) {
#pragma nounroll
            for (int rep = ((probe >> ((pb + 3 - 1) & 7)) & 1) ? 0 : 1; rep < 2; ++rep) {
            const bool nostore = (rep == 0); (void)nostore;
            PHASE_PTRS
            SchedD S; S.ord.init(64, 24, Fp.G, bid); S.A = (const char*)Hb; S.B = (const char*)(wb + WB_W2T);
            EpiD E{Yb, V1b, Gb, SLAB};
            g8::gemm_stream(Fp.lds, Fp.wave * 64 + lane_id(), 2048u, 2048u, S, E);
            if (rep == 0) xcd_barrier_if(multi, bar);
            }
            SEAM(pb + 3);
        }
        if (IN(pb + 4)) {
#pragma nounroll
            for (int rep = ((probe >> ((pb + 4 - 1) & 7)) & 1) ? 0 : 1; rep < 2; ++rep) {
            const bool nostore = (rep == 0); (void)nostore;
            PHASE_PTRS
            phaseE(Fp, la, ws, nostore, l, V1b, Yb, SLAB);
            if (rep == 0) xcd_barrier_if(multi, bar);
            }
            SEAM(pb + 4);
        }
        if (IN(pb + 5)) {
#pragma nounroll
            for (int rep = ((probe >> ((pb + 5 - 1) & 7)) & 1) ? 0 : 1; rep < 2; ++rep) {
            const bool nostore = (rep == 0); (void)nostore;
            PHASE_PTRS
            SchedF S; S.ord.init(64, 4, Fp.G, bid); S.A = (const char*)Yb; S.B = (const char*)(wb + WB_WPT);
            EpiF E{Gb, Hb};
            g8::gemm_stream(Fp.lds, Fp.wave * 64 + lane_id(), (unsigned)(YLD * 2), (unsigned)(YLD * 2), S, E);
            if (rep == 0) xcd_barrier_if(multi, bar);
            }
            SEAM(pb + 5);
        }
        if (IN(pb + 6)) {
#pragma nounroll
            for (int rep = ((probe >> ((pb + 6 - 1) & 7)) & 1) ? 0 : 1; rep < 2; ++rep) {
            const bool nostore = (rep == 0); (void)nostore;
            PHASE_PTRS
            SchedG S; S.ord.init(64, 4, Fp.G, bid); S.A = (const char*)Hb; S.B = (const char*)(wb + WB_WOT);
            EpiG E{Ob};
            g8::gemm_stream(Fp.lds, Fp.wave * 64 + lane_id(), 2048u, 2048u, S, E);
            if (rep == 0) xcd_barrier_if(multi, bar);
            }
            SEAM(pb + 6);
        }
        if (IN(pb + 7)) {
#pragma nounroll
            for (int rep = ((probe >> ((pb + 7 - 1) & 7)) & 1) ? 0 : 1; rep < 2; ++rep) {
            const bool nostore = (rep == 0); (void)nostore;
            PHASE_PTRS
            const float* xin = (l == 0) ? la.in[I_X] : la.out;
            norm_rows(Fp, nostore, xin, Ob, la.in[I_POST_G] + l * DM, la.out, (l + 1 < DEPTH) ? la.in[I_PRE_G] + (l + 1) * DM : nullptr, Hb);
            if (l + 1 < DEPTH) convert_weights(Fp, la, ws, l + 1);
            if (rep == 0) xcd_barrier_if(multi, bar);
            }
            SEAM(pb + 7);
        }
    }
#undef IN
#undef SEAM
}

#ifndef MK_PROBE
#define MK_PROBE 0
#endif
#ifndef MK_PER_PHASE
#define MK_PER_PHASE 0
#endif
static int mk_setup(size_t ws_size) {
    static int grid = 0;
    if (grid == 0) {
        if (ws_size < WS_END) { fprintf(stderr, "kernel_launch: workspace too small: %zu < %zu\n", ws_size, (size_t)WS_END); grid = -1; return grid; }
        int dev = 0, cus = 0, per_cu = 0;
        if (hipGetDevice(&dev) != hipSuccess || hipDeviceGetAttribute(&cus, hipDeviceAttributeMultiprocessorCount, dev) != hipSuccess) { grid = -1; return grid; }
        if (hipFuncSetAttribute((const void*)mk_fwd, hipFuncAttributeMaxDynamicSharedMemorySize, LDS_BYTES) != hipSuccess) { fprintf(stderr, "kernel_launch: hipFuncSetAttribute failed\n"); grid = -1; return grid; }
        if (hipOccupancyMaxActiveBlocksPerMultiprocessor(&per_cu, (const void*)mk_fwd, NWAVES * 64, LDS_BYTES) != hipSuccess || per_cu < 1)
            fprintf(stderr, "kernel_launch: occupancy query reports %d blocks/CU\n", per_cu);
        (void)hipGetLastError();
        grid = cus;
        if (grid != 256) fprintf(stderr, "kernel_launch: note: %d CUs (tile schedules assume 256)\n", grid);
    }
    return grid;
}
static void mk_launch(void* const* d_in, void* d_out, void* d_ws, hipStream_t stream, int grid, int lo, int hi) {
    Args a{};
    for (int i = 0; i < N_INPUTS; ++i) a.in[i] = (const float*)d_in[i];
    a.out = (float*)d_out; a.ws = (unsigned char*)d_ws; a.ph_lo = lo; a.ph_hi = hi; a.probe = MK_PROBE; a.pad = 0;
    hipLaunchKernelGGL(mk_fwd, dim3(grid), dim3(NWAVES * 64), LDS_BYTES, stream, a);
}
extern "C" void kernel_launch(void* const* d_in, const int* in_sizes, int n_in, void* d_out, int out_size, void* d_ws, size_t ws_size, hipStream_t stream) {
    const int grid = mk_setup(ws_size); if (grid < 0) return;
    hipMemsetAsync((char*)d_ws + WS_CTL, 0, CTL_ZERO_BYTES, stream);
#if MK_PER_PHASE
    for (int ph = 0; ph < N_PHASES; ++ph) mk_launch(d_in, d_out, d_ws, stream, grid, ph, ph + 1);
#else
    mk_launch(d_in, d_out, d_ws, stream, grid, 0, N_PHASES);
#endif
}
```

Before: 2.061 ms.

## Restructure LRU into single-pass flagged scan, bf16 output buffer, and rebalance phases

Result: faster. 1.743 ms (-15.5%).

```diff
diff --git a/kernel.hip b/kernel.hip
--- a/kernel.hip
+++ b/kernel.hip
@@ -175,11 +175,11 @@
     asm volatile("s_waitcnt vmcnt(0)" ::: "memory");
     __syncthreads();
     if (threadIdx.x == 0) {
-        unsigned* bar = b.bar;
+        unsigned* bar = b.bar; unsigned bx = b.x; asm volatile("" : "+s"(bar), "+s"(bx));
         __builtin_amdgcn_s_waitcnt(0);
         unsigned nloc = b.st[0], nx = b.st[1];
-        if (nloc == 0u) { xcd_barrier_complete(bar, b.x, nloc, nx); b.st[0] = nloc; b.st[1] = nx; }
-        const unsigned old = xb_add(&bar[XB_XSUB(b.x)], 1u);
+        if (nloc == 0u) { xcd_barrier_complete(bar, bx, nloc, nx); b.st[0] = nloc; b.st[1] = nx; }
+        const unsigned old = xb_add(&bar[XB_XSUB(bx)], 1u);
         const unsigned gen = old / nloc;
         if (old + 1u == (gen + 1u) * nloc) {
             __builtin_amdgcn_fence(__ATOMIC_RELEASE, "agent");
@@ -189,10 +189,10 @@
             if (og + 1u == (tg + 1u) * nx) xb_add(&bar[XB_TOPGEN], 1u);
             else XB_SPIN(xb_ld(&bar[XB_TOPGEN]) == tg, bar);
             __builtin_amdgcn_fence(__ATOMIC_ACQUIRE, "agent");
-            xb_add(&bar[XB_XGEN(b.x)], 1u);
+            xb_add(&bar[XB_XGEN(bx)], 1u);
             asm volatile("s_waitcnt vmcnt(0)" ::: "memory");
         } else {
-            XB_SPIN(xb_ld(&bar[XB_XGEN(b.x)]) == gen, bar);
+            XB_SPIN(xb_ld(&bar[XB_XGEN(bx)]) == gen, bar);
             __builtin_amdgcn_fence(__ATOMIC_ACQUIRE, "agent");
             asm volatile("s_waitcnt vmcnt(0)" ::: "memory");
         }
@@ -245,6 +245,9 @@
 struct Frame { LAS unsigned char* lds; int wave, vcu, G; };
 __device__ __forceinline__ int lane_id() { int l; asm volatile("v_mbcnt_lo_u32_b32 %0, -1, 0\n\tv_mbcnt_hi_u32_b32 %0, -1, %0" : "=v"(l)); return l; }
 
+__device__ __forceinline__ float softplus_neg(float x) { const float e = __expf(-x);
+    const float p = e * (1.f - e * (0.5f - e * (0.33333334f - e * (0.25f - e * (0.2f - e * (0.16666667f - e * (0.14285715f - e * 0.125f)))))));
+    return (e < 0.2f) ? p : __logf(1.f + e); }
 struct MapW1 { __device__ __forceinline__ int operator()(int j) const {
     if (j < 384) return 3072 + j; if (j < 640) return 3456 + (j - 384); if (j < 704) { const int jj = j - 640, g = jj >> 3, e = jj & 7; return 3712 + (e < 4 ? 4 * g + e : 32 + 4 * g + (e - 4)); } if (j < 768) return -1;
     if (j < 2048) return 4800 + (j - 768); if (j < 3328) return 6080 + (j - 2048); return 3776 + (j - 3328); } };
@@ -260,8 +263,12 @@
 __device__ __forceinline__ void tr_item(const float* W, int ldw, int nkb  , bf16_t* WT, int ldt, const Map map, const float* kscale, LAS float* scr, int item, int lane) {
     const int kb = item % nkb, nb = item / nkb, k0 = 64 * kb, n0 = 32 * nb;
     const int nn = lane & 31; const int sc = map(n0 + nn);
-#pragma unroll 8
-    for (int i = 0; i < 32; ++i) { const int kk = 2 * i + (lane >> 5); float v = (sc >= 0) ? W[(size_t)(k0 + kk) * ldw + sc] : 0.f; if (kscale) v *= kscale[k0 + kk]; scr[kk * 33 + nn] = v; }
+    float wv[32];
+    const float* wp = W + (size_t)(k0 + (lane >> 5)) * ldw + (sc >= 0 ? sc : 0);
+#pragma unroll
+    for (int i = 0; i < 32; ++i) wv[i] = (sc >= 0) ? wp[(size_t)(2 * i) * ldw] : 0.f;
+#pragma unroll
+    for (int i = 0; i < 32; ++i) { const int kk = 2 * i + (lane >> 5); float v = wv[i]; if (kscale) v *= kscale[k0 + kk]; scr[kk * 33 + nn] = v; }
     LDS_WAIT(); asm volatile("" ::: "memory");
     const int c = lane & 7;
 #pragma unroll
@@ -298,7 +305,7 @@
         lwa[i] = f2bf(va); lwx[i] = f2bf(vx); }
     { float* lct = (float*)(ws + WS_LCT); const float* cw = a.in[I_CONV_W] + (size_t)l * 4 * 1280;
       for (int c = gt; c < 1280; c += NGT) { f32x4 v0 = {cw[c], cw[1280 + c], cw[2560 + c], cw[3840 + c]};
-          f32x4 v1 = {a.in[I_CONV_B][l * 1280 + c], a.in[I_B_A][l * 1280 + c], a.in[I_B_X][l * 1280 + c], -8.f * log1pf(expf(-a.in[I_LAM][l * 1280 + c]))};
+          f32x4 v1 = {a.in[I_CONV_B][l * 1280 + c], a.in[I_B_A][l * 1280 + c], a.in[I_B_X][l * 1280 + c], -8.f * softplus_neg(a.in[I_LAM][l * 1280 + c])};
           *(f32x4*)(lct + c * 8) = v0; *(f32x4*)(lct + c * 8 + 4) = v1; } }
     bf16_t* gmw = (bf16_t*)(ws + WS_GMW); const float* gws = a.in[I_GM_WS] + (size_t)l * 4 * 128 * 128;
     for (int i = gt; i < 4 * 128 * 128; i += NGT) { const int j = i & 127, ii = (i >> 7) & 127; gmw[i] = f2bf(((j >> 6) <= (ii >> 6)) ? gws[i] : 0.f); }
@@ -309,17 +316,25 @@
     for (int i = gt; i < 2048 * 32; i += NGT) { const int s = i >> 5, fi = i & 31; const float inv_freq = powf(10000.f, -(float)(2 * fi) / 64.f); const float ang = (float)s * inv_freq;
         cs[i] = cosf(ang); sn[i] = sinf(ang); }
 }
-__device__ __forceinline__ void norm_rows(const Frame& F, const bool nostore, const float* xin, const float* o, const float* g_post, float* xout, const float* g_pre, bf16_t* h) {
+__device__ __forceinline__ void norm_rows(const Frame& F, const bool nostore, const float* xin, const bf16_t* o, const float* g_post, float* xout, const float* g_pre, bf16_t* h) {
     const int gw = F.vcu * NWAVES + F.wave, NGW = F.G * NWAVES; const int lane = lane_id();
+    f32x4 v[4], ov[4], nv[4]; u32x2 nov[4];
+    if (gw < T) {
+#pragma unroll
+        for (int j = 0; j < 4; ++j) { nv[j] = *((const f32x4*)(xin + (size_t)gw * DM) + lane + 64 * j); nov[j] = o ? *((const u32x2*)(o + (size_t)gw * DM) + lane + 64 * j) : (u32x2){0u, 0u}; }
+    }
     for (int m = gw; m < T; m += NGW) {
-        const f32x4* xr = (const f32x4*)(xin + (size_t)m * DM) + lane;
-        f32x4 v[4];
-#pragma unroll
-        for (int j = 0; j < 4; ++j) v[j] = xr[64 * j];
+#pragma unroll
+        for (int j = 0; j < 4; ++j) { v[j] = nv[j]; ov[j] = (f32x4){bf_lo(nov[j].x), bf_hi(nov[j].x), bf_lo(nov[j].y), bf_hi(nov[j].y)}; }
+        const int mn = m + NGW;
+        if (mn < T) {
+#pragma unroll
+            for (int j = 0; j < 4; ++j) { nv[j] = *((const f32x4*)(xin + (size_t)mn * DM) + lane + 64 * j); if (o) nov[j] = *((const u32x2*)(o + (size_t)mn * DM) + lane + 64 * j); }
+        }
         if (o) {
-            const f32x4* orow = (const f32x4*)(o + (size_t)m * DM) + lane; f32x4 ov[4]; float s = 0.f;
-#pragma unroll
-            for (int j = 0; j < 4; ++j) { ov[j] = orow[64 * j]; s += (ov[j].x * ov[j].x + ov[j].y * ov[j].y) + (ov[j].z * ov[j].z + ov[j].w * ov[j].w); }
+            float s = 0.f;
+#pragma unroll
+            for (int j = 0; j < 4; ++j) s += (ov[j].x * ov[j].x + ov[j].y * ov[j].y) + (ov[j].z * ov[j].z + ov[j].w * ov[j].w);
             const float r = rsqrtf(wave_sum(s) * (1.f / DM) + EPS);
             f32x4* xo = (f32x4*)(xout + (size_t)m * DM) + lane;
 #pragma unroll
@@ -374,9 +389,17 @@
     }
 };
 
+struct SchedZ {
+    int v; const char* A; const char* B;
+    __device__ __forceinline__ bool next(int i, UnitD& u) const { if (i > 0 || (v & 3) != 0 || v >= 256) return false; const int pm = v >> 2;
+        u.A = A + (size_t)pm * 256 * 2048; u.B = B + (size_t)16 * 256 * 2048; u.nt = 16; u.pm = pm; u.pn = 16; u.kind = 0; return true; }
+};
 struct SchedQKV {
-    g8::TileOrder ord; const char* misc; const char* wq; const char* wkv;
-    __device__ __forceinline__ bool next(int i, UnitD& u) const { int pm, pn; if (!ord.tile(i, pm, pn)) return false;
+    int v; const char* misc; const char* wq; const char* wkv;
+    __device__ __forceinline__ bool next(int i, UnitD& u) const { if (v >= 256) return false; const int role = v & 3, pm = v >> 2; int pn;
+        if (role == 0) { if (i > 0) return false; pn = 0; }
+        else if (role == 1) { if (i > 4) return false; pn = (i == 0) ? 1 : 5 + i; }
+        else { if (i > 3) return false; pn = (i < 2) ? (2 * role - 2 + i) : (10 + 2 * (role - 2) + (i - 2)); }
         u.pm = pm; u.pn = pn; u.kind = 0;
         if (pn < 6) { u.A = misc + (size_t)pm * 256 * 1536; u.B = wq + (size_t)pn * 256 * 768; u.nt = 6; }
         else { u.A = misc + (size_t)pm * 256 * 1536 + 384 * 2; u.B = wkv + (size_t)(pn - 6) * 256 * 768; u.nt = 4; }
@@ -479,15 +502,16 @@
         u.A = A + (size_t)pm * 256 * 2048; u.B = B + (size_t)pn * 256 * 2048; u.nt = 16; u.pm = pm; u.pn = pn; u.kind = 0; return true; }
 };
 struct EpiG {
-    float* o;
+    bf16_t* o;
     __device__ __forceinline__ void operator()(f32x4 (&acc)[2][2][4][2], const UnitD& u, int wr, int wc, int fr, int fq) const {
         const int rowp = wr * 64 + fr, lc = wc * 32 + 8 * fq;
 #pragma unroll
         for (int ai = 0; ai < 2; ++ai)
 #pragma unroll
-            for (int m = 0; m < 4; ++m) { float* p = o + ((size_t)u.pm * 256 + rowp + ai * 128 + m * 16) * 1024 + 256 * u.pn + lc;
-#pragma unroll
-                for (int bj = 0; bj < 2; ++bj) { *(f32x4*)(p + bj * 128) = acc[ai][bj][m][0]; *(f32x4*)(p + bj * 128 + 4) = acc[ai][bj][m][1]; } }
+            for (int m = 0; m < 4; ++m) { bf16_t* p = o + ((size_t)u.pm * 256 + rowp + ai * 128 + m * 16) * 1024 + 256 * u.pn + lc;
+#pragma unroll
+                for (int bj = 0; bj < 2; ++bj) { const f32x4 v0 = acc[ai][bj][m][0], v1 = acc[ai][bj][m][1];
+                    u32x4 w; w.x = pk_bf16(v0.x, v0.y); w.y = pk_bf16(v0.z, v0.w); w.z = pk_bf16(v1.x, v1.y); w.w = pk_bf16(v1.z, v1.w); *(u32x4*)(p + bj * 128) = w; } }
     }
 };
 typedef float f32x2v __attribute__((ext_vector_type(2)));
@@ -552,12 +576,6 @@
 #pragma unroll
                 for (int ks = 0; ks < 3; ++ks) { const size_t wo = ((size_t)blk * 80 + 16 * (ct + 1) + cl) * 96 + 32 * ks + 8 * kg; wA[cur ^ 1][ks] = *(const bf16x8*)(lwa + wo); wX[cur ^ 1][ks] = *(const bf16x8*)(lwx + wo); } }
             const f32x4 c1 = *(const f32x4*)(lct + c * 8 + 4); const float ba_c = c1.y, bx_c = c1.z, sp8 = c1.w;
-            float zv[4][4];
-            if (PASS == 2) {
-#pragma unroll
-                for (int rt = 0; rt < 4; ++rt)
-#pragma unroll
-                    for (int e = 0; e < 4; ++e) zv[rt][e] = bf1(y[(r0 + 16 * rt + 4 * kg + e) * YLD + 2048 + c]); }
             f32x4 ra[4], rx[4];
 #pragma unroll
             for (int rt = 0; rt < 4; ++rt) { ra[rt] = (f32x4){0.f, 0.f, 0.f, 0.f}; rx[rt] = (f32x4){0.f, 0.f, 0.f, 0.f}; }
@@ -584,17 +602,164 @@
                 else {
                     float eA = __shfl(iA, lane - 16), eB = __shfl(iB, lane - 16); if (kg == 0) { eA = 1.f; eB = 0.f; }
                     float h = eA * hin + eB;
-                    bf16_t* yp = y + (r0 + 16 * rt + 4 * kg) * YLD + 2048 + c;
-#pragma unroll
-                    for (int e = 0; e < 4; ++e) { h = av[e] * h + bv[e]; if (!nostore) yp[(size_t)e * YLD] = f2bf(h * zv[rt][e]); }
+#pragma unroll
+                    for (int e = 0; e < 4; ++e) { h = av[e] * h + bv[e]; *(LAS bf16_t*)(xt + (16 * rt + 4 * kg + e + 3) * 208 + (16 * ct + cl) * 2) = f2bf(h); }
                     hin = tA * hin + tB;
                 }
             }
             if (PASS == 1) { if (kg == 0) *(f32x2v*)(agg + (((size_t)b * 32 + k) * 1280 + c) * 2) = (f32x2v){totA, totB}; }
         }
         LDS_WAIT(); asm volatile("" ::: "memory");
+        if (PASS == 2) {
+            int ln = lane; asm volatile("" : "+v"(ln));
+            bf16_t* ybase = y + r0 * YLD + 2048 + blk * 80; u32x4 zc[10];
+#pragma unroll
+            for (int i = 0; i < 10; ++i) { const int idx = ln + 64 * i; const int row = idx / 10, ch = idx - row * 10; zc[i] = *(const u32x4*)(ybase + (unsigned)(row * YLD + ch * 8)); }
+#pragma unroll
+            for (int i = 0; i < 10; ++i) { const int idx = ln + 64 * i; const int row = idx / 10, ch = idx - row * 10; const u32x4 hv = *(const LAS u32x4*)(xt + (row + 3) * 208 + ch * 16); u32x4 o;
+                o.x = pk_bf16(bf_lo(hv.x) * bf_lo(zc[i].x), bf_hi(hv.x) * bf_hi(zc[i].x)); o.y = pk_bf16(bf_lo(hv.y) * bf_lo(zc[i].y), bf_hi(hv.y) * bf_hi(zc[i].y));
+                o.z = pk_bf16(bf_lo(hv.z) * bf_lo(zc[i].z), bf_hi(hv.z) * bf_hi(zc[i].z)); o.w = pk_bf16(bf_lo(hv.w) * bf_lo(zc[i].w), bf_hi(hv.w) * bf_hi(zc[i].w));
+                if (!nostore) *(u32x4*)(ybase + (unsigned)(row * YLD + ch * 8)) = o; }
+            LDS_WAIT(); asm volatile("" ::: "memory");
+        }
     }
     if (PASS == 2) __syncthreads();
+}
+
+constexpr int CW_LRUF = 8192;
+__device__ __forceinline__ void lru_single(const Frame& F, const unsigned char* ws, unsigned* ctl, const bool nostore, int l, int item, const bf16_t* xcb, bf16_t* y, float* agg) {
+    const int b = item >> 5, k = item & 31; const size_t r0 = (size_t)b * SEQ + (size_t)k * 64;
+    int lane_ = lane_id(); asm volatile("" : "+v"(lane_));
+    const int lane = lane_, cl = lane & 15, kg = lane >> 4;
+    LAS unsigned char* xt = F.lds + F.wave * 16384;
+    const bf16_t* lwa = (const bf16_t*)(ws + WS_LW); const bf16_t* lwx = lwa + 16 * 80 * 96;
+    const float* lct = (const float*)(ws + WS_LCT);
+    const unsigned epoch = (unsigned)l + 1u;
+    unsigned* flags = ctl + CW_LRUF + b * 32 * 16;
+    unsigned long long* agg64 = (unsigned long long*)agg;
+#pragma unroll 1
+    for (int bi = 0; bi < 2; ++bi) {
+        const int blk = 2 * F.wave + bi;
+        {
+            u32x4 xch[11]; int ln = lane; asm volatile("" : "+v"(ln));
+            const bf16_t* xbase = xcb + (r0 - 3) * 1280 + blk * 80;
+#pragma unroll
+            for (int i = 0; i < 11; ++i) { const int idx = ln + 64 * i; const int row = idx / 10, ch = idx - row * 10; xch[i] = (u32x4){0u, 0u, 0u, 0u};
+                if (idx < 670 && !(k == 0 && row < 3)) xch[i] = *(const u32x4*)(xbase + (unsigned)(row * 1280 + ch * 8)); }
+#pragma unroll
+            for (int i = 0; i < 11; ++i) { const int idx = ln + 64 * i; const int row = idx / 10, ch = idx - row * 10; if (idx < 670) *(LAS u32x4*)(xt + row * 208 + ch * 16) = xch[i]; }
+            LAS u32x4* z = (LAS u32x4*)(xt + (lane + 3) * 208 + 160); z[0] = (u32x4){0u, 0u, 0u, 0u}; z[1] = (u32x4){0u, 0u, 0u, 0u};
+        }
+        LDS_WAIT(); asm volatile("" ::: "memory");
+#pragma unroll
+        for (int ct = 0; ct < 5; ++ct) { const int c = blk * 80 + 16 * ct + cl; const f32x4 cw = *(const f32x4*)(lct + c * 8); const float cb = lct[c * 8 + 4];
+            float xv[4][7];
+#pragma unroll
+            for (int rt = 0; rt < 4; ++rt)
+#pragma unroll
+                for (int j = 0; j < 7; ++j) xv[rt][j] = bf1(*(const LAS bf16_t*)(xt + (16 * rt + 4 * kg + j) * 208 + (16 * ct + cl) * 2));
+            asm volatile("" ::: "memory");
+#pragma unroll
+            for (int rt = 0; rt < 4; ++rt)
+#pragma unroll
+                for (int e = 0; e < 4; ++e) { const float v = cb + cw.x * xv[rt][e] + cw.y * xv[rt][e + 1] + cw.z * xv[rt][e + 2] + cw.w * xv[rt][e + 3];
+                    *(LAS bf16_t*)(xt + (16 * rt + 4 * kg + e + 3) * 208 + (16 * ct + cl) * 2) = f2bf(v); }
+            asm volatile("" ::: "memory"); }
+        LDS_WAIT(); asm volatile("" ::: "memory");
+        bf16x8 af[4][3];
+#pragma unroll
+        for (int rt = 0; rt < 4; ++rt)
+#pragma unroll
+            for (int ks = 0; ks < 3; ++ks) af[rt][ks] = *(const LAS bf16x8*)(xt + (16 * rt + cl + 3) * 208 + (32 * ks + 8 * kg) * 2);
+        bf16x8 wA[2][3], wX[2][3];
+#pragma unroll
+        for (int ks = 0; ks < 3; ++ks) { const size_t wo = ((size_t)blk * 80 + cl) * 96 + 32 * ks + 8 * kg; wA[0][ks] = *(const bf16x8*)(lwa + wo); wX[0][ks] = *(const bf16x8*)(lwx + wo); }
+        unsigned pk[5][4][2];
+#pragma unroll
+        for (int ct = 0; ct < 5; ++ct) { const int c = blk * 80 + 16 * ct + cl; const int cur = ct & 1;
+            if (ct + 1 < 5) {
+#pragma unroll
+                for (int ks = 0; ks < 3; ++ks) { const size_t wo = ((size_t)blk * 80 + 16 * (ct + 1) + cl) * 96 + 32 * ks + 8 * kg; wA[cur ^ 1][ks] = *(const bf16x8*)(lwa + wo); wX[cur ^ 1][ks] = *(const bf16x8*)(lwx + wo); } }
+            const f32x4 c1 = *(const f32x4*)(lct + c * 8 + 4); const float ba_c = c1.y, bx_c = c1.z, sp8 = c1.w;
+            f32x4 ra[4], rx[4];
+#pragma unroll
+            for (int rt = 0; rt < 4; ++rt) { ra[rt] = (f32x4){0.f, 0.f, 0.f, 0.f}; rx[rt] = (f32x4){0.f, 0.f, 0.f, 0.f}; }
+#pragma unroll
+            for (int ks = 0; ks < 3; ++ks)
+#pragma unroll
+                for (int rt = 0; rt < 4; ++rt) { ra[rt] = __builtin_amdgcn_mfma_f32_16x16x32_bf16(af[rt][ks], wA[cur][ks], ra[rt], 0, 0, 0); rx[rt] = __builtin_amdgcn_mfma_f32_16x16x32_bf16(af[rt][ks], wX[cur][ks], rx[rt], 0, 0, 0); }
+            float hl = 0.f, pl = 1.f;
+#pragma unroll
+            for (int rt = 0; rt < 4; ++rt) { float av[4], bv[4];
+#pragma unroll
+                for (int e = 0; e < 4; ++e) { const float r = fsigmoid(ra[rt][e] + ba_c), ig = fsigmoid(rx[rt][e] + bx_c);
+                    const float aa = __expf(sp8 * r); const float mult = sqrtf(fmaxf(1.f - aa * aa, 0.f));
+                    const float xcv = bf1(*(const LAS bf16_t*)(xt + (16 * rt + 4 * kg + e + 3) * 208 + (16 * ct + cl) * 2));
+                    av[e] = aa; bv[e] = mult * ig * xcv; }
+                float sA = av[0], sB = bv[0];
+#pragma unroll
+                for (int e = 1; e < 4; ++e) { sB = av[e] * sB + bv[e]; sA *= av[e]; }
+                float iA = sA, iB = sB;
+                { const float pA = __shfl(iA, lane - 16), pB = __shfl(iB, lane - 16); if (kg >= 1) { iB = iA * pB + iB; iA = iA * pA; } }
+                { const float pA = __shfl(iA, lane - 32), pB = __shfl(iB, lane - 32); if (kg >= 2) { iB = iA * pB + iB; iA = iA * pA; } }
+                const float tA = __shfl(iA, 48 + cl), tB = __shfl(iB, 48 + cl);
+                float eA = __shfl(iA, lane - 16), eB = __shfl(iB, lane - 16); if (kg == 0) { eA = 1.f; eB = 0.f; }
+                float h = eA * hl + eB, pp = eA * pl, P[4];
+#pragma unroll
+                for (int e = 0; e < 4; ++e) { h = av[e] * h + bv[e]; pp *= av[e]; P[e] = pp;
+                    *(LAS bf16_t*)(xt + (16 * rt + 4 * kg + e + 3) * 208 + (16 * ct + cl) * 2) = f2bf(h); }
+                pk[ct][rt][0] = pk_bf16(P[0], P[1]); pk[ct][rt][1] = pk_bf16(P[2], P[3]);
+                hl = tA * hl + tB; pl *= tA;
+            }
+            if (kg == 0) __hip_atomic_store(agg64 + ((size_t)b * 32 + k) * 1280 + c, ((unsigned long long)__float_as_uint(hl) << 32) | (unsigned long long)__float_as_uint(pl), __ATOMIC_RELAXED, __HIP_MEMORY_SCOPE_AGENT);
+        }
+        asm volatile("s_waitcnt vmcnt(0)" ::: "memory");
+        if (lane == 0) __hip_atomic_store(flags + k * 16 + blk, epoch, __ATOMIC_RELAXED, __HIP_MEMORY_SCOPE_AGENT);
+        if (k > 0) {
+            for (unsigned spins = 0; spins < (1u << 20); ++spins) {
+                const unsigned f = (lane < k) ? __hip_atomic_load(flags + lane * 16 + blk, __ATOMIC_RELAXED, __HIP_MEMORY_SCOPE_AGENT) : epoch;
+                if (__all(f == epoch)) break;
+                __builtin_amdgcn_s_sleep(2);
+            }
+            float fa[5], fb[5];
+#pragma unroll
+            for (int ct = 0; ct < 5; ++ct) { fa[ct] = 1.f; fb[ct] = 0.f; }
+            const int j0 = (k * kg) >> 2, j1 = (k * (kg + 1)) >> 2;
+            const unsigned long long* ag0 = agg64 + (size_t)b * 32 * 1280 + blk * 80 + cl;
+#pragma unroll 2
+            for (int j = j0; j < j1; ++j) {
+                unsigned long long w[5];
+#pragma unroll
+                for (int ct = 0; ct < 5; ++ct) w[ct] = __hip_atomic_load(ag0 + (size_t)j * 1280 + 16 * ct, __ATOMIC_RELAXED, __HIP_MEMORY_SCOPE_AGENT);
+#pragma unroll
+                for (int ct = 0; ct < 5; ++ct) { const float A = __uint_as_float((unsigned)w[ct]), B = __uint_as_float((unsigned)(w[ct] >> 32)); fb[ct] = A * fb[ct] + B; fa[ct] *= A; } }
+#pragma unroll
+            for (int ct = 0; ct < 5; ++ct) { float iA = fa[ct], iB = fb[ct];
+                { const float pA = __shfl(iA, lane - 16), pB = __shfl(iB, lane - 16); if (kg >= 1) { iB = iA * pB + iB; iA = iA * pA; } }
+                { const float pA = __shfl(iA, lane - 32), pB = __shfl(iB, lane - 32); if (kg >= 2) { iB = iA * pB + iB; iA = iA * pA; } }
+                const float cin = __shfl(iB, 48 + cl);
+#pragma unroll
+                for (int rt = 0; rt < 4; ++rt) { const float P[4] = {bf_lo(pk[ct][rt][0]), bf_hi(pk[ct][rt][0]), bf_lo(pk[ct][rt][1]), bf_hi(pk[ct][rt][1])};
+#pragma unroll
+                    for (int e = 0; e < 4; ++e) { LAS bf16_t* hp = (LAS bf16_t*)(xt + (16 * rt + 4 * kg + e + 3) * 208 + (16 * ct + cl) * 2); *hp = f2bf(bf1(*hp) + P[e] * cin); } } }
+        }
+        LDS_WAIT(); asm volatile("" ::: "memory");
+        {
+            int ln = lane; asm volatile("" : "+v"(ln));
+            bf16_t* ybase = y + r0 * YLD + 2048 + blk * 80; u32x4 zc[10];
+#pragma unroll
+            for (int i = 0; i < 10; ++i) { const int idx = ln + 64 * i; const int row = idx / 10, ch = idx - row * 10; zc[i] = *(const u32x4*)(ybase + (unsigned)(row * YLD + ch * 8)); }
+#pragma unroll
+            for (int i = 0; i < 10; ++i) { const int idx = ln + 64 * i; const int row = idx / 10, ch = idx - row * 10; const u32x4 hv = *(const LAS u32x4*)(xt + (row + 3) * 208 + ch * 16); u32x4 o;
+                o.x = pk_bf16(bf_lo(hv.x) * bf_lo(zc[i].x), bf_hi(hv.x) * bf_hi(zc[i].x)); o.y = pk_bf16(bf_lo(hv.y) * bf_lo(zc[i].y), bf_hi(hv.y) * bf_hi(zc[i].y));
+                o.z = pk_bf16(bf_lo(hv.z) * bf_lo(zc[i].z), bf_hi(hv.z) * bf_hi(zc[i].z)); o.w = pk_bf16(bf_lo(hv.w) * bf_lo(zc[i].w), bf_hi(hv.w) * bf_hi(zc[i].w));
+                if (!nostore) *(u32x4*)(ybase + (unsigned)(row * YLD + ch * 8)) = o; }
+            LDS_WAIT(); asm volatile("" ::: "memory");
+        }
+    }
+}
+__device__ __forceinline__ void phaseB_lru(const Frame& F, const unsigned char* ws, unsigned* ctl, const bool nostore, int l, const bf16_t* xc, bf16_t* y, float* agg) {
+    for (int item = F.vcu; item < NBATCH * 32; item += F.G) lru_single(F, ws, ctl, nostore, l, item, xc, y, agg);
 }
 
 __device__ __forceinline__ void phaseB_extra(const Frame& F, const Args& a, const unsigned char* ws, int l, const bf16_t* misc, bf16_t* kr, const bf16_t* xc, float* agg, const float* cs, const float* sn) {
@@ -722,13 +887,24 @@
     float rli[16];
 #pragma unroll
     for (int r = 0; r < 16; ++r) rli[r] = __builtin_amdgcn_rcpf(li_l[crow(r, hi)]);
+    __syncthreads();
+    int hi2 = hi, r32b = r32, ln = lane; asm volatile("" : "+v"(hi2), "+v"(r32b), "+v"(ln));
+    LAS unsigned char* stg = lds + wid * 8704;
+#pragma unroll
+    for (int r = 0; r < 16; ++r) { const int orow = (r & 3) + 8 * (r >> 2) + 4 * hi2;
+#pragma unroll
+        for (int d0 = 0; d0 < 4; ++d0) *(LAS bf16_t*)(stg + orow * 272 + (d0 * 32 + r32b) * 2) = f2bf(o[d0][r] * rli[r]); }
+    asm volatile("s_waitcnt lgkmcnt(0)" ::: "memory");
     bf16_t* Ow = Y + (rowbase + q0 + wid * 32) * YLD + 1024 + hd * 128;
-    int hi2 = hi, r32b = r32; asm volatile("" : "+v"(hi2), "+v"(r32b));
-    const unsigned eoff = (unsigned)(4 * hi2 * YLD + r32b);
-#pragma unroll
-    for (int r = 0; r < 16; ++r) { const unsigned ro = eoff + (unsigned)(((r & 3) + 8 * (r >> 2)) * YLD);
-#pragma unroll
-        for (int d0 = 0; d0 < 4; ++d0) { bf16_t* p = Ow + (ro + d0 * 32); const bf16_t ov = f2bf(o[d0][r] * rli[r] * bf1(*p)); if (!nostore) *p = ov; } }
+    u32x4 zb[8];
+#pragma unroll
+    for (int i = 0; i < 8; ++i) { const int row = i * 4 + (ln >> 4), ch = ln & 15; zb[i] = *(const u32x4*)(Ow + (unsigned)(row * YLD + ch * 8)); }
+#pragma unroll
+    for (int i = 0; i < 8; ++i) { const int row = i * 4 + (ln >> 4), ch = ln & 15; const u32x4 ov = *(const LAS u32x4*)(stg + row * 272 + ch * 16); u32x4 w;
+        w.x = pk_bf16(bf_lo(ov.x) * bf_lo(zb[i].x), bf_hi(ov.x) * bf_hi(zb[i].x)); w.y = pk_bf16(bf_lo(ov.y) * bf_lo(zb[i].y), bf_hi(ov.y) * bf_hi(zb[i].y));
+        w.z = pk_bf16(bf_lo(ov.z) * bf_lo(zb[i].z), bf_hi(ov.z) * bf_hi(zb[i].z)); w.w = pk_bf16(bf_lo(ov.w) * bf_lo(zb[i].w), bf_hi(ov.w) * bf_hi(zb[i].w));
+        if (!nostore) *(u32x4*)(Ow + (unsigned)(row * YLD + ch * 8)) = w; }
+    asm volatile("s_waitcnt lgkmcnt(0)" ::: "memory");
     __syncthreads();
 #undef ATT_SLOAD
 #undef ATT_SWRITE
@@ -777,12 +953,14 @@
               *(LAS unsigned*)(vnT + (c8 * 8 + e) * 272 + lane * 4) = pk_bf16(na, nbv); } } }
     const bf16_t* gmw = (const bf16_t*)(ws + WS_GMW) + (size_t)g * 128 * 128;
     const float* bs = a.in[I_GM_BS] + l * 512 + g * 128;
-    bf16_t* ybase = y + t0 * YLD + g * 256 + 16 * (2 * w) + 4 * kg;
-    u32x2 pa[8][2]; float bsv[8];
-#pragma unroll
-    for (int ct = 0; ct < 8; ++ct) { bsv[ct] = bs[16 * ct + cl];
-#pragma unroll
-        for (int r = 0; r < 2; ++r) pa[ct][r] = *(const u32x2*)(ybase + (unsigned)((16 * ct + cl) * YLD + 16 * r)); }
+    bf16_t* ybase = y + t0 * YLD + g * 256;
+    const int tid = w * 64 + lane;
+    u32x4 pa[8];
+#pragma unroll
+    for (int i = 0; i < 8; ++i) { const int idx = tid + 512 * i; pa[i] = *(const u32x4*)(ybase + (unsigned)((idx >> 5) * YLD + (idx & 31) * 8)); }
+    float bsv[8];
+#pragma unroll
+    for (int ct = 0; ct < 8; ++ct) bsv[ct] = bs[16 * ct + cl];
     bf16x8 wf[2][4];
 #pragma unroll
     for (int ks = 0; ks < 2; ++ks) wf[0][ks] = *(const bf16x8*)(gmw + (size_t)cl * 128 + 32 * ks + 8 * kg);
@@ -792,6 +970,8 @@
     for (int r = 0; r < 2; ++r)
 #pragma unroll
         for (int ks = 0; ks < 4; ++ks) af[r][ks] = *(const LAS bf16x8*)(vnT + (16 * (2 * w + r) + cl) * 272 + (32 * ks + 8 * kg) * 2);
+    LDS_WAIT(); __syncthreads();
+    LAS unsigned char* stg = vnT;
 #pragma unroll
     for (int ct = 0; ct < 8; ++ct) { const int cur = ct & 1;
         if (ct + 1 < 8) {
@@ -802,16 +982,24 @@
         for (int ks = 0; ks < 4; ++ks) if (ks < ((ct < 4) ? 2 : 4)) {
             acc[0] = __builtin_amdgcn_mfma_f32_16x16x32_bf16(af[0][ks], wf[cur][ks], acc[0], 0, 0, 0); acc[1] = __builtin_amdgcn_mfma_f32_16x16x32_bf16(af[1][ks], wf[cur][ks], acc[1], 0, 0, 0); }
 #pragma unroll
-        for (int r = 0; r < 2; ++r) { u32x2 o; const u32x2 p_ = pa[ct][r];
-            o.x = pk_bf16(bf_lo(p_.x) * (acc[r][0] + bsv[ct]), bf_hi(p_.x) * (acc[r][1] + bsv[ct])); o.y = pk_bf16(bf_lo(p_.y) * (acc[r][2] + bsv[ct]), bf_hi(p_.y) * (acc[r][3] + bsv[ct]));
-            if (!nostore) *(u32x2*)(ybase + (unsigned)((16 * ct + cl) * YLD + 16 * r)) = o; }
-    }
-    __syncthreads();
+        for (int r = 0; r < 2; ++r) { u32x2 o; o.x = pk_bf16(acc[r][0] + bsv[ct], acc[r][1] + bsv[ct]); o.y = pk_bf16(acc[r][2] + bsv[ct], acc[r][3] + bsv[ct]);
+            *(LAS u32x2*)(stg + (16 * ct + cl) * 528 + (16 * (2 * w + r) + 4 * kg) * 2) = o; }
+    }
+    LDS_WAIT(); __syncthreads();
+#pragma unroll
+    for (int i = 0; i < 8; ++i) { const int idx = tid + 512 * i; const u32x4 sv = *(const LAS u32x4*)(stg + (idx >> 5) * 528 + (idx & 31) * 16); u32x4 o;
+        o.x = pk_bf16(bf_lo(pa[i].x) * bf_lo(sv.x), bf_hi(pa[i].x) * bf_hi(sv.x)); o.y = pk_bf16(bf_lo(pa[i].y) * bf_lo(sv.y), bf_hi(pa[i].y) * bf_hi(sv.y));
+        o.z = pk_bf16(bf_lo(pa[i].z) * bf_lo(sv.z), bf_hi(pa[i].z) * bf_hi(sv.z)); o.w = pk_bf16(bf_lo(pa[i].w) * bf_lo(sv.w), bf_hi(pa[i].w) * bf_hi(sv.w));
+        if (!nostore) *(u32x4*)(ybase + (unsigned)((idx >> 5) * YLD + (idx & 31) * 8)) = o; }
+    LDS_WAIT(); __syncthreads();
 }
 __device__ __forceinline__ void phaseE(const Frame& F, const Args& a, const unsigned char* ws, const bool nostore, int l, const bf16_t* v1, bf16_t* y, const float* vslab) {
     for (int item = F.vcu; item < 512; item += F.G) gmlp_item(F, a, ws, nostore, l, item, v1, y, vslab);
 }
 constexpr int N_PHASES = 1 + 8 * DEPTH;
+#ifndef MK_PER_PHASE
+#define MK_PER_PHASE 0
+#endif
 #ifndef MK_MAX_PHASE
 #define MK_MAX_PHASE N_PHASES
 #endif
@@ -826,12 +1014,17 @@
     for (int u = threadIdx.x; u < (LDS_BYTES - RING_BYTES) / 4; u += NWAVES * 64) ((LAS unsigned*)(F.lds + RING_BYTES))[u] = 0u;
     __syncthreads();
     unsigned* ctl = (unsigned*)(args.ws + WS_CTL);
-    const int lo = args.ph_lo, hi = args.ph_hi, probe = args.probe;
+#if MK_PER_PHASE
+    const int lo = args.ph_lo, hi = args.ph_hi;
     const bool multi = (hi - lo) > 1;
+#else
+    constexpr int lo = 0, hi = N_PHASES;
+    constexpr bool multi = true;
+#endif
     XcdBarrier bar; bar.bar = ctl + CW_BAR; bar.x = 0; bar.st = nullptr;
     if (multi) bar = xcd_barrier_post(ctl + CW_BAR, MISCW + 8);
 #define IN(k) (lo <= (k) && (k) < hi)
-#define SEAM(k) do { if (IN((k) + 1)) { xcd_barrier(bar); if (probe & 256) xcd_barrier(bar); } } while (0)
+#define SEAM(k) do { if (IN((k) + 1)) xcd_barrier(bar); } while (0)
 #define xcd_barrier_if(c, b) do { if (c) xcd_barrier(b); } while (0)
 
 typedef const __attribute__((address_space(4))) Args* KArgP;
@@ -841,16 +1034,14 @@
     unsigned char* ws = la.ws; asm volatile("" : "+s"(ws)); Frame Fp = F; int bid = (int)blockIdx.x; asm volatile("" : "+s"(Fp.wave), "+s"(Fp.vcu), "+s"(Fp.G), "+s"(bid)); (void)bid; \
     bf16_t* Hb = (bf16_t*)(ws + WS_H); bf16_t* Yb = (bf16_t*)(ws + WS_Y); \
     bf16_t* MISCb = (bf16_t*)(ws + WS_MISC); bf16_t* XCb = (bf16_t*)(ws + WS_XC); bf16_t* Qb = (bf16_t*)(ws + WS_Q); bf16_t* VVb = (bf16_t*)(ws + WS_VV); bf16_t* KRb = (bf16_t*)(ws + WS_KR); \
-    bf16_t* V1b = (bf16_t*)(ws + WS_V1); bf16_t* Gb = (bf16_t*)(ws + WS_G); float* Ob = (float*)(ws + WS_O); \
+    bf16_t* V1b = (bf16_t*)(ws + WS_V1); bf16_t* Gb = (bf16_t*)(ws + WS_G); bf16_t* Ob = (bf16_t*)(ws + WS_O); \
     float* SLAB = (float*)(ws + WS_SLAB); float* AGG = (float*)(ws + WS_AGG); const float* CS = (const float*)(ws + WS_ROPE); const float* SN = CS + 2048 * 32; \
     const unsigned char* wb = ws + WS_WB; (void)Hb; (void)Yb; (void)MISCb; (void)XCb; (void)Qb; (void)VVb; (void)KRb; (void)V1b; (void)Gb; (void)Ob; (void)SLAB; (void)AGG; (void)CS; (void)SN; (void)wb;
     if (IN(0)) {
-#pragma nounroll
-        for (int rep = (probe & 512) ? 0 : 1; rep < 2; ++rep) { PHASE_PTRS
+        { PHASE_PTRS
         convert_weights(Fp, la, ws, 0);
         rope_table(Fp, ws);
         norm_rows(Fp, false, la.in[I_X], nullptr, nullptr, nullptr, la.in[I_PRE_G], Hb);
-        if (rep == 0) xcd_barrier_if(multi, bar);
         }
         SEAM(0);
     }
@@ -858,100 +1049,73 @@
     for (int l = 0; l < DEPTH; ++l) {
         const int pb = 1 + 8 * l;
         if (IN(pb + 0)) {
-#pragma nounroll
-            for (int rep = ((probe >> ((pb + 0 - 1) & 7)) & 1) ? 0 : 1; rep < 2; ++rep) {
-            const bool nostore = (rep == 0); (void)nostore;
+            { const bool nostore = false; (void)nostore;
             PHASE_PTRS
-            SchedA S; S.ord.init(64, 17, Fp.G, bid); S.A = (const char*)Hb; S.B = (const char*)(wb + WB_W1T);
+            SchedA S; S.ord.init(64, 16, Fp.G, bid); S.A = (const char*)Hb; S.B = (const char*)(wb + WB_W1T);
             EpiA E{MISCb, XCb, Yb, SLAB, KRb, CS, SN};
             g8::gemm_stream(Fp.lds, Fp.wave * 64 + lane_id(), 2048u, 2048u, S, E);
-            if (rep == 0) xcd_barrier_if(multi, bar);
             }
             SEAM(pb + 0);
         }
         if (IN(pb + 1)) {
-#pragma nounroll
-            for (int rep = ((probe >> ((pb + 1 - 1) & 7)) & 1) ? 0 : 1; rep < 2; ++rep) {
-            const bool nostore = (rep == 0); (void)nostore;
+            { const bool nostore = false; (void)nostore;
             PHASE_PTRS
-            SchedQKV S; S.ord.init(64, 14, Fp.G, bid); S.misc = (const char*)MISCb; S.wq = (const char*)(wb + WB_WQT); S.wkv = (const char*)(wb + WB_WKVT);
+            { SchedZ SZ; SZ.v = Fp.vcu; SZ.A = (const char*)Hb; SZ.B = (const char*)(wb + WB_W1T); EpiA EZ{MISCb, XCb, Yb, SLAB, KRb, CS, SN};
+              g8::gemm_stream(Fp.lds, Fp.wave * 64 + lane_id(), 2048u, 2048u, SZ, EZ); }
+            SchedQKV S; S.v = Fp.vcu; S.misc = (const char*)MISCb; S.wq = (const char*)(wb + WB_WQT); S.wkv = (const char*)(wb + WB_WKVT);
             EpiQKV E{Qb, Yb, VVb, SLAB, CS, SN};
             g8::gemm_stream(Fp.lds, Fp.wave * 64 + lane_id(), 1536u, 768u, S, E);
-            if (probe & 1024) { xcd_barrier_if(multi, bar); g8::gemm_stream(Fp.lds, Fp.wave * 64 + lane_id(), 1536u, 768u, S, E); }
-            phaseB_extra(Fp, la, ws, l, MISCb, KRb, XCb, AGG, CS, SN);
-            if (probe & 2048) { xcd_barrier_if(multi, bar); phaseB_extra(Fp, la, ws, l, MISCb, KRb, XCb, AGG, CS, SN); }
-            if (rep == 0) xcd_barrier_if(multi, bar);
+            phaseB_lru(Fp, ws, (unsigned*)(ws + WS_CTL), nostore, l, XCb, Yb, AGG);
             }
             SEAM(pb + 1);
         }
         if (IN(pb + 2)) {
-#pragma nounroll
-            for (int rep = ((probe >> ((pb + 2 - 1) & 7)) & 1) ? 0 : 1; rep < 2; ++rep) {
-            const bool nostore = (rep == 0); (void)nostore;
+            { const bool nostore = false; (void)nostore;
             PHASE_PTRS
-            if (probe & 4096) { phaseC_att(Fp, true, Qb, Yb, VVb, KRb); xcd_barrier_if(multi, bar); }
-            if (probe & 8192) { phaseC_lru(Fp, la, ws, true, l, Yb, XCb, AGG); xcd_barrier_if(multi, bar); }
             phaseC_att(Fp, nostore, Qb, Yb, VVb, KRb);
-            phaseC_lru(Fp, la, ws, nostore, l, Yb, XCb, AGG);
-            if (rep == 0) xcd_barrier_if(multi, bar);
             }
             SEAM(pb + 2);
         }
         if (IN(pb + 3)) {
-#pragma nounroll
-            for (int rep = ((probe >> ((pb + 3 - 1) & 7)) & 1) ? 0 : 1; rep < 2; ++rep) {
-            const bool nostore = (rep == 0); (void)nostore;
+            { const bool nostore = false; (void)nostore;
             PHASE_PTRS
             SchedD S; S.ord.init(64, 24, Fp.G, bid); S.A = (const char*)Hb; S.B = (const char*)(wb + WB_W2T);
             EpiD E{Yb, V1b, Gb, SLAB};
             g8::gemm_stream(Fp.lds, Fp.wave * 64 + lane_id(), 2048u, 2048u, S, E);
-            if (rep == 0) xcd_barrier_if(multi, bar);
             }
             SEAM(pb + 3);
         }
         if (IN(pb + 4)) {
-#pragma nounroll
-            for (int rep = ((probe >> ((pb + 4 - 1) & 7)) & 1) ? 0 : 1; rep < 2; ++rep) {
-            const bool nostore = (rep == 0); (void)nostore;
+            { const bool nostore = false; (void)nostore;
             PHASE_PTRS
             phaseE(Fp, la, ws, nostore, l, V1b, Yb, SLAB);
-            if (rep == 0) xcd_barrier_if(multi, bar);
             }
             SEAM(pb + 4);
         }
         if (IN(pb + 5)) {
-#pragma nounroll
-            for (int rep = ((probe >> ((pb + 5 - 1) & 7)) & 1) ? 0 : 1; rep < 2; ++rep) {
-            const bool nostore = (rep == 0); (void)nostore;
+            { const bool nostore = false; (void)nostore;
             PHASE_PTRS
             SchedF S; S.ord.init(64, 4, Fp.G, bid); S.A = (const char*)Yb; S.B = (const char*)(wb + WB_WPT);
             EpiF E{Gb, Hb};
             g8::gemm_stream(Fp.lds, Fp.wave * 64 + lane_id(), (unsigned)(YLD * 2), (unsigned)(YLD * 2), S, E);
-            if (rep == 0) xcd_barrier_if(multi, bar);
             }
             SEAM(pb + 5);
         }
         if (IN(pb + 6)) {
-#pragma nounroll
-            for (int rep = ((probe >> ((pb + 6 - 1) & 7)) & 1) ? 0 : 1; rep < 2; ++rep) {
-            const bool nostore = (rep == 0); (void)nostore;
+            { const bool nostore = false; (void)nostore;
             PHASE_PTRS
             SchedG S; S.ord.init(64, 4, Fp.G, bid); S.A = (const char*)Hb; S.B = (const char*)(wb + WB_WOT);
             EpiG E{Ob};
             g8::gemm_stream(Fp.lds, Fp.wave * 64 + lane_id(), 2048u, 2048u, S, E);
-            if (rep == 0) xcd_barrier_if(multi, bar);
             }
             SEAM(pb + 6);
         }
         if (IN(pb + 7)) {
-#pragma nounroll
-            for (int rep = ((probe >> ((pb + 7 - 1) & 7)) & 1) ? 0 : 1; rep < 2; ++rep) {
-            const bool nostore = (rep == 0); (void)nostore;
+            { const bool nostore = false; (void)nostore;
             PHASE_PTRS
             const float* xin = (l == 0) ? la.in[I_X] : la.out;
             norm_rows(Fp, nostore, xin, Ob, la.in[I_POST_G] + l * DM, la.out, (l + 1 < DEPTH) ? la.in[I_PRE_G] + (l + 1) * DM : nullptr, Hb);
             if (l + 1 < DEPTH) convert_weights(Fp, la, ws, l + 1);
-            if (rep == 0) xcd_barrier_if(multi, bar);
             }
             SEAM(pb + 7);
         }
@@ -962,9 +1126,6 @@
 
 #ifndef MK_PROBE
 #define MK_PROBE 0
-#endif
-#ifndef MK_PER_PHASE
-#define MK_PER_PHASE 0
 #endif
 static int mk_setup(size_t ws_size) {
     static int grid = 0;
```
